# Kernel optimization log

Hardware: AMD Instinct MI355X
Metric: run time of the kernel (lower is better)

The kernel has to match this reference:

```python
"""One inference step (DEPTH layers) of a hybrid decoder trunk serving a prompt group and a sample group with the same weights.

Trunk: even layers = parallel head groups of a multi-scale causal pooling mixer (A) and a chunked causal spatial-gating MLP (B) behind one combined input projection and one output projection; odd layers = short gated convolution mixer (C). Every mixer branch carries its own SiLU gate path (Mamba-style widening, no separate channel mixer). Every layer then cross-attends (4 heads) into 256 memory tokens. Pre-RMSNorm, plain residual adds, final RMSNorm. No positional encoding (all mixers are position-aware by construction).

Inputs:
  x_prompt    (BATCH, SEQ, D_MODEL)          prompt tokens, positions 0..SEQ-1
  x_sample    (DEC_BATCH, DEC_SEQ, D_MODEL)  new tokens at positions PAST_LEN..PAST_LEN+DEC_SEQ-1
  mem_prompt  (BATCH, N_MEM, D_MODEL)        memory tokens of the prompt group
  state_pool  (N_EVEN, DEC_BATCH, POOL_CTX, W_A)   last 15 pooling-input rows per even layer
  state_conv  (N_ODD, DEC_BATCH, CONV_CTX, W_C)    last 2 convolution-input rows per odd layer
  cache_mem_k (DEPTH, DEC_BATCH, N_MEM, XA_HEADS, XA_HD)  memory keys per layer
  cache_mem_v (DEPTH, DEC_BATCH, N_MEM, XA_HEADS, XA_HD)  memory values per layer
  followed by the weights.
N_EVEN = (DEPTH + 1) // 2, N_ODD = DEPTH // 2.

Output tuple:
  y_prompt          (BATCH, SEQ, D_MODEL)
  y_sample          (DEC_BATCH, DEC_SEQ, D_MODEL)
  new_pool_prompt   (N_EVEN, BATCH, POOL_CTX, W_A)
  new_pool_sample   (N_EVEN, DEC_BATCH, POOL_CTX, W_A)
  new_conv_prompt   (N_ODD, BATCH, CONV_CTX, W_C)
  new_conv_sample   (N_ODD, DEC_BATCH, CONV_CTX, W_C)
  new_sgu_v_sample  (N_EVEN, DEC_BATCH, DEC_SEQ, W_B)   normalised v rows opening the new 128-chunk
  new_mem_k_prompt  (DEPTH, BATCH, N_MEM, XA_HEADS, XA_HD)
  new_mem_v_prompt  (DEPTH, BATCH, N_MEM, XA_HEADS, XA_HD)
"""
import jax, jax.numpy as jnp
from jax import lax

D_MODEL = 1024
BATCH = 8
SEQ = 2048
DEPTH = 4
DEC_BATCH = 128
DEC_SEQ = 1
PAST_LEN = 16384

W_A = D_MODEL
W_B = D_MODEL
W_C = 2 * D_MODEL
POOL_WINDOWS = (2, 4, 8, 16)
POOL_GROUPS = 4
POOL_GW = W_A // POOL_GROUPS
POOL_CTX = 15
SGU_GROUPS = 4
SGU_GW = W_B // SGU_GROUPS
CHUNK = 128
CONV_WIDTH = 3
CONV_CTX = CONV_WIDTH - 1
N_MEM = 256
XA_HEADS = 4
XA_HD = D_MODEL // XA_HEADS
EPS = 1e-6


def rms_norm(x, g):
    xf = x.astype(jnp.float32)
    y = xf * lax.rsqrt(jnp.mean(xf * xf, axis=-1, keepdims=True) + EPS)
    return (y * g.astype(jnp.float32)).astype(x.dtype)


def causal_multi_pool(ext, n_new, pos0):
    """ext: (b, POOL_CTX + n_new, W_A), context rows then new rows.
    Returns trailing-window mean minus the token for the n_new rows, per channel group."""
    n_ctx = ext.shape[1] - n_new
    cs = jnp.cumsum(ext.astype(jnp.float32), axis=1)
    cs = jnp.pad(cs, ((0, 0), (1, 0), (0, 0)))
    pos = pos0 + jnp.arange(n_new)
    outs = []
    for g, w in enumerate(POOL_WINDOWS):
        sl = slice(g * POOL_GW, (g + 1) * POOL_GW)
        hi = cs[:, n_ctx + 1:n_ctx + 1 + n_new, sl]
        lo = cs[:, n_ctx + 1 - w:n_ctx + 1 - w + n_new, sl]
        cnt = jnp.minimum(pos + 1, w).astype(jnp.float32)[None, :, None]
        outs.append((hi - lo) / cnt)
    mean = jnp.concatenate(outs, axis=-1)
    return (mean - ext[:, n_ctx:].astype(jnp.float32)).astype(ext.dtype)


def chunk_spatial_mix(v, w_s, b_s):
    """v: (b, L, W_B); sequence starts on a chunk boundary. Causal per-chunk position mixing per head group."""
    b, L, _ = v.shape
    n_chunks = -(-L // CHUNK)
    lp = n_chunks * CHUNK
    vp = jnp.pad(v, ((0, 0), (0, lp - L), (0, 0))).reshape(b, n_chunks, CHUNK, SGU_GROUPS, SGU_GW)
    mask = jnp.tril(jnp.ones((CHUNK, CHUNK), dtype=bool))
    w = jnp.where(mask[None], w_s, jnp.zeros_like(w_s))
    mixed = jnp.einsum('gts,bnsgc->bntgc', w, vp) + b_s.T[None, None, :, :, None]
    return mixed.reshape(b, lp, W_B)[:, :L]


def pool_sgu_mixer(h, pool_buf, pos0, w_in, pool_maps, pool_scale, sgu_w, sgu_b, sgu_g, w_out):
    """h: (b, L, D). Returns mixer output, new pooling buffer, normalised v rows."""
    b, L, _ = h.shape
    z = h @ w_in
    xa = z[..., :W_A]
    ga = z[..., W_A:2 * W_A]
    u = z[..., 2 * W_A:2 * W_A + W_B]
    v = z[..., 2 * W_A + W_B:2 * W_A + 2 * W_B]
    gb = z[..., 2 * W_A + 2 * W_B:]
    ext = jnp.concatenate([pool_buf, xa], axis=1)
    pooled = causal_multi_pool(ext, L, pos0).reshape(b, L, POOL_GROUPS, POOL_GW)
    ya = jnp.einsum('blgc,gcd->blgd', pooled, pool_maps).reshape(b, L, W_A) * pool_scale
    ya = ya * jax.nn.silu(ga)
    vn = rms_norm(v, sgu_g)
    yb = u * chunk_spatial_mix(vn, sgu_w, sgu_b) * jax.nn.silu(gb)
    out = jnp.concatenate([ya, yb], axis=-1) @ w_out
    return out, ext[:, -POOL_CTX:], vn


def short_conv_mixer(h, conv_buf, w_in, conv_w, w_out):
    """h: (b, L, D). y = W_out(B * conv3(C * x) * silu(g))."""
    L = h.shape[1]
    z = h @ w_in
    bg = z[..., :W_C]
    cg = z[..., W_C:2 * W_C]
    xc = z[..., 2 * W_C:3 * W_C]
    g = z[..., 3 * W_C:]
    ext = jnp.concatenate([conv_buf, cg * xc], axis=1)
    y = conv_w[0] * ext[:, 0:L] + conv_w[1] * ext[:, 1:L + 1] + conv_w[2] * ext[:, 2:L + 2]
    out = (bg * y * jax.nn.silu(g)) @ w_out
    return out, ext[:, -CONV_CTX:]


def memory_kv(mem, g, w_k, w_v):
    b, m, _ = mem.shape
    mn = rms_norm(mem, g)
    k = (mn @ w_k).reshape(b, m, XA_HEADS, XA_HD)
    v = (mn @ w_v).reshape(b, m, XA_HEADS, XA_HD)
    return k, v


def cross_attend(h, k, v, w_q, w_o):
    b, L, _ = h.shape
    q = (h @ w_q).reshape(b, L, XA_HEADS, XA_HD)
    s = jnp.einsum('blhd,bmhd->bhlm', q, k).astype(jnp.float32) * (XA_HD ** -0.5)
    p = jax.nn.softmax(s, axis=-1).astype(v.dtype)
    o = jnp.einsum('bhlm,bmhd->blhd', p, v).reshape(b, L, D_MODEL)
    return o @ w_o


def setup_inputs(seed: int = 0) -> dict:
    key = jax.random.key(seed)
    ks = jax.random.split(key, 26)
    n_even = (DEPTH + 1) // 2
    n_odd = DEPTH // 2

    def nrm(k, shape, scale=1.0):
        return jax.random.normal(k, shape, jnp.float32) * scale

    return {
        "x_prompt": nrm(ks[0], (BATCH, SEQ, D_MODEL)),
        "x_sample": nrm(ks[1], (DEC_BATCH, DEC_SEQ, D_MODEL)),
        "mem_prompt": nrm(ks[2], (BATCH, N_MEM, D_MODEL)),
        "state_pool": nrm(ks[3], (n_even, DEC_BATCH, POOL_CTX, W_A)),
        "state_conv": nrm(ks[4], (n_odd, DEC_BATCH, CONV_CTX, W_C)),
        "cache_mem_k": nrm(ks[5], (DEPTH, DEC_BATCH, N_MEM, XA_HEADS, XA_HD)),
        "cache_mem_v": nrm(ks[6], (DEPTH, DEC_BATCH, N_MEM, XA_HEADS, XA_HD)),
        "norm_mix_g": 1.0 + nrm(ks[7], (DEPTH, D_MODEL), 0.05),
        "norm_xattn_g": 1.0 + nrm(ks[8], (DEPTH, D_MODEL), 0.05),
        "norm_mem_g": 1.0 + nrm(ks[9], (DEPTH, D_MODEL), 0.05),
        "w_in_ab": nrm(ks[10], (n_even, D_MODEL, 2 * W_A + 3 * W_B), D_MODEL ** -0.5),
        "pool_maps": nrm(ks[11], (n_even, POOL_GROUPS, POOL_GW, POOL_GW), POOL_GW ** -0.5),
        "pool_scale": 0.5 + nrm(ks[12], (n_even, W_A), 0.05),
        "sgu_w": nrm(ks[13], (n_even, SGU_GROUPS, CHUNK, CHUNK), CHUNK ** -0.5),
        "sgu_b": 1.0 + nrm(ks[14], (n_even, SGU_GROUPS, CHUNK), 0.1),
        "sgu_g": 1.0 + nrm(ks[15], (n_even, W_B), 0.05),
        "w_out_ab": nrm(ks[16], (n_even, W_A + W_B, D_MODEL), (W_A + W_B) ** -0.5),
        "w_in_c": nrm(ks[17], (n_odd, D_MODEL, 4 * W_C), D_MODEL ** -0.5),
        "conv_w": nrm(ks[18], (n_odd, CONV_WIDTH, W_C), CONV_WIDTH ** -0.5),
        "w_out_c": nrm(ks[19], (n_odd, W_C, D_MODEL), W_C ** -0.5),
        "w_q": nrm(ks[20], (DEPTH, D_MODEL, D_MODEL), D_MODEL ** -0.5),
        "w_k": nrm(ks[21], (DEPTH, D_MODEL, D_MODEL), D_MODEL ** -0.5),
        "w_v": nrm(ks[22], (DEPTH, D_MODEL, D_MODEL), D_MODEL ** -0.5),
        "w_o": nrm(ks[23], (DEPTH, D_MODEL, D_MODEL), D_MODEL ** -0.5),
        "norm_final_g": 1.0 + nrm(ks[24], (D_MODEL,), 0.05),
    }


def reference(x_prompt, x_sample, mem_prompt, state_pool, state_conv, cache_mem_k, cache_mem_v,
              norm_mix_g, norm_xattn_g, norm_mem_g, w_in_ab, pool_maps, pool_scale, sgu_w, sgu_b,
              sgu_g, w_out_ab, w_in_c, conv_w, w_out_c, w_q, w_k, w_v, w_o, norm_final_g):
    bp = x_prompt.shape[0]
    xp, xs = x_prompt, x_sample
    pool_p, pool_s, conv_p, conv_s, vrows_s, mem_k_p, mem_v_p = [], [], [], [], [], [], []
    for i in range(DEPTH):
        j = i // 2
        hp = rms_norm(xp, norm_mix_g[i])
        hs = rms_norm(xs, norm_mix_g[i])
        if i % 2 == 0:
            prm = (w_in_ab[j], pool_maps[j], pool_scale[j], sgu_w[j], sgu_b[j], sgu_g[j], w_out_ab[j])
            zero_buf = jnp.zeros((bp, POOL_CTX, W_A), xp.dtype)
            op, buf_p, _ = pool_sgu_mixer(hp, zero_buf, 0, *prm)
            os_, buf_s, v_s = pool_sgu_mixer(hs, state_pool[j], PAST_LEN, *prm)
            pool_p.append(buf_p)
            pool_s.append(buf_s)
            vrows_s.append(v_s)
        else:
            zero_buf = jnp.zeros((bp, CONV_CTX, W_C), xp.dtype)
            op, buf_p = short_conv_mixer(hp, zero_buf, w_in_c[j], conv_w[j], w_out_c[j])
            os_, buf_s = short_conv_mixer(hs, state_conv[j], w_in_c[j], conv_w[j], w_out_c[j])
            conv_p.append(buf_p)
            conv_s.append(buf_s)
        xp = xp + op
        xs = xs + os_
        kp, vp = memory_kv(mem_prompt, norm_mem_g[i], w_k[i], w_v[i])
        mem_k_p.append(kp)
        mem_v_p.append(vp)
        xp = xp + cross_attend(rms_norm(xp, norm_xattn_g[i]), kp, vp, w_q[i], w_o[i])
        xs = xs + cross_attend(rms_norm(xs, norm_xattn_g[i]), cache_mem_k[i], cache_mem_v[i], w_q[i], w_o[i])
    y_prompt = rms_norm(xp, norm_final_g)
    y_sample = rms_norm(xs, norm_final_g)
    return (y_prompt, y_sample, jnp.stack(pool_p), jnp.stack(pool_s), jnp.stack(conv_p), jnp.stack(conv_s),
            jnp.stack(vrows_s), jnp.stack(mem_k_p), jnp.stack(mem_v_p))
```

## Files before the change

kernel.hip:

```cpp
#include <hip/hip_runtime.h>
#include <cstdio>
#include <cstdint>
#ifndef REP_MASK
#define REP_MASK 0
#endif
__device__ __forceinline__ int hw_lane() { int l; asm volatile("v_mbcnt_lo_u32_b32 %0, -1, 0\n\tv_mbcnt_hi_u32_b32 %0, -1, %0" : "=v"(l)); return l; }
namespace pg8 {
#define PG8_LAS __attribute__((address_space(3)))
typedef unsigned short bf16_t;
typedef short bf16x8 __attribute__((ext_vector_type(8)));
typedef float f32x4 __attribute__((ext_vector_type(4)));
typedef unsigned u32x4 __attribute__((ext_vector_type(4)));
constexpr int BM = 256, BK = 64, HALF = 128, HTB = HALF * BK * 2  , STAGE_BYTES = 8 * HTB, NXCD = 8, WGM = 8;

__host__ __device__ __forceinline__ int lds_byte(int r, int c) { const int st = (r >> 4) * 2 + (c >> 5), rr = r & 15, cc = c & 31, ob = rr * 64 + cc * 2; return st * 1024 + (ob ^ (((ob >> 9) & 1) << 5)); }
__host__ __device__ __forceinline__ void stage_rc(int b, int& R, int& C) { const int st = b / 1024, sb = b % 1024, swz = sb ^ (((sb >> 9) & 1) << 5); R = (st >> 1) * 16 + swz / 64; C = (st & 1) * 32 + (swz % 64) / 2; }
__host__ __device__ __forceinline__ int perm32(int rho) { const int n = rho >> 4, i = rho & 15; return 8 * (i >> 2) + 4 * n + (i & 3); }

struct Unit { int pm, pn; };
struct Gemm { const bf16_t* A; const bf16_t* Bt; int M, N, K; };

struct StaticOrder {
    int nM, nN, nwg, G, c;
    __host__ __device__ __forceinline__ void init(int M, int N, int G_, int c_) { nM = M / BM; nN = N / BM; nwg = nM * nN; G = G_; c = c_; }
    __host__ __device__ __forceinline__ bool next(int i, Unit& u) const {
        const long L = (long)i * G + c; if (L >= nwg) return false;
        int wgid = (int)L; { const int q = nwg / NXCD, r = nwg % NXCD, xcd = wgid % NXCD, off = wgid / NXCD; wgid = (xcd < r ? xcd * (q + 1) : r * (q + 1) + (xcd - r) * q) + off; }
        const int nig = WGM * nN, gid = wgid / nig, fm = gid * WGM, gsz = (nM - fm) < WGM ? (nM - fm) : WGM;
        u.pm = fm + ((wgid % nig) % gsz); u.pn = (wgid % nig) / gsz; return true;
    }
    __device__ __forceinline__ void a_ready(const Unit&) const {}
    __device__ __forceinline__ void done(const Unit&) const {}
};

typedef float f32x2cv __attribute__((ext_vector_type(2))); typedef __bf16 bf16x2cv __attribute__((ext_vector_type(2)));
__device__ __forceinline__ unsigned cvt_pk_bf16(float lo, float hi) { const f32x2cv v = {lo, hi}; return __builtin_bit_cast(unsigned, __builtin_convertvector(v, bf16x2cv)); }
template <class Epi, class Sched, bool ALIGN_EPI = false, bool SP2 = false>
__device__ __forceinline__ void gemm_phase(PG8_LAS unsigned char* lds, const Gemm g, const Sched& S, const Epi& E, const int wave_id) {
    int tid_ = (wave_id << 6) | hw_lane(); asm volatile("" : "+v"(tid_));
    const int tid = tid_, wid = __builtin_amdgcn_readfirstlane(tid >> 6), lane = tid & 63, wr = wid >> 2, wc = wid & 3, fr = lane & 15, fq = lane >> 4;
    const int K = g.K, nt = K / BK;
    unsigned voffA[2], voffB[2];
#pragma unroll
    for (int i = 0; i < 2; ++i) { int R, C; stage_rc(tid * 16 + i * 8192, R, C); const int Rb = Epi::PERM ? ((R & ~31) + perm32(R & 31)) : R;
        voffA[i] = (unsigned)(R * K + C) * 2u; voffB[i] = (unsigned)(Rb * K + C) * 2u; }
    const size_t kstep = (size_t)(BK * 2);
    const size_t hstep = (size_t)HALF * K * 2;
    const size_t tstep = 2 * hstep;
    const unsigned ldsw = (unsigned)wid * 1024u;
    const int aoff = lds_byte(wr * 64 + fr, fq * 8), boff = lds_byte(wc * 32 + fr, fq * 8);
#define PG8_SA(b, h) (((b) * 2 + (h)) * HTB)
#define PG8_SB(b, h) ((4 + (b) * 2 + (h)) * HTB)
#define PG8_STAGE(bufoff, gbase, voff) do { _Pragma("unroll") for (int _i = 0; _i < 2; ++_i) \
        __builtin_amdgcn_global_load_lds((const unsigned*)((const char*)(gbase) + (voff)[_i]), (PG8_LAS unsigned*)(lds + (bufoff) + ldsw + _i * 8192), 16, 0, 0); } while (0)
#define PG8_LDA(dst, b, h) do { _Pragma("unroll") for (int m = 0; m < 4; ++m) _Pragma("unroll") for (int k = 0; k < 2; ++k) dst[m][k] = *(const PG8_LAS bf16x8*)(lds + PG8_SA(b, h) + aoff + m * 2048 + k * 1024); } while (0)
#define PG8_LDB(dst, b, h) do { _Pragma("unroll") for (int n = 0; n < 2; ++n) _Pragma("unroll") for (int k = 0; k < 2; ++k) dst[n][k] = *(const PG8_LAS bf16x8*)(lds + PG8_SB(b, h) + boff + n * 2048 + k * 1024); } while (0)
#define PG8_MMA(ai, bj, At, Bt) do { __builtin_amdgcn_s_setprio(1); _Pragma("unroll") for (int m = 0; m < 4; ++m) _Pragma("unroll") for (int n = 0; n < 2; ++n) _Pragma("unroll") for (int k = 0; k < 2; ++k) \
        acc[ai][bj][m][n] = __builtin_amdgcn_mfma_f32_16x16x32_bf16(Bt[n][k], At[m][k], acc[ai][bj][m][n], 0, 0, 0); __builtin_amdgcn_s_setprio(0); } while (0)
#define PG8_WAIT_V(n) asm volatile("s_waitcnt vmcnt(" #n ")" ::: "memory")
#define PG8_WAIT_L(n) asm volatile("s_waitcnt lgkmcnt(" #n ")" ::: "memory")
#define PG8_BAR __builtin_amdgcn_s_barrier()
#define PG8_SCHED __builtin_amdgcn_sched_barrier(0)
    Unit cur, nxt; int ui = 0;
    if (!S.next(0, cur)) return;
    f32x4 acc[2][2][4][2];
#pragma unroll
    for (int a = 0; a < 2; ++a)
#pragma unroll
        for (int b = 0; b < 2; ++b)
#pragma unroll
            for (int m = 0; m < 4; ++m)
#pragma unroll
                for (int n = 0; n < 2; ++n) acc[a][b][m][n] = (f32x4){0.f, 0.f, 0.f, 0.f};
    bf16x8 At[4][2], B0[2][2], B1[2][2];
    const char* cA = (const char*)g.A + (size_t)cur.pm * tstep; const char* cB = (const char*)g.Bt + (size_t)cur.pn * tstep;
    S.a_ready(cur);
    if constexpr (SP2) {
        PG8_STAGE(PG8_SB(0, 0), cB, voffB); PG8_STAGE(PG8_SB(0, 1), cB + hstep, voffB); PG8_STAGE(PG8_SA(0, 0), cA, voffA); PG8_STAGE(PG8_SA(0, 1), cA + hstep, voffA);
        if (wr == 1) PG8_BAR;
        PG8_WAIT_V(2); PG8_BAR;
        PG8_STAGE(PG8_SB(1, 0), cB + kstep, voffB); PG8_STAGE(PG8_SA(1, 0), cA + kstep, voffA); PG8_STAGE(PG8_SB(1, 1), cB + hstep + kstep, voffB);
        PG8_WAIT_V(6); PG8_BAR;
    } else {
        PG8_STAGE(PG8_SB(0, 0), cB, voffB); PG8_STAGE(PG8_SA(0, 0), cA, voffA); PG8_STAGE(PG8_SB(0, 1), cB + hstep, voffB); PG8_STAGE(PG8_SA(0, 1), cA + hstep, voffA);
        if (wr == 1) PG8_BAR;
        PG8_WAIT_V(4); PG8_BAR;
        PG8_STAGE(PG8_SB(1, 0), cB + kstep, voffB); PG8_STAGE(PG8_SA(1, 0), cA + kstep, voffA); PG8_STAGE(PG8_SB(1, 1), cB + hstep + kstep, voffB);
        PG8_WAIT_V(6); PG8_BAR;
    }
    for (;;) {
        const bool has_next = S.next(ui + 1, nxt);
        const char* nA = has_next ? (const char*)g.A + (size_t)nxt.pm * tstep : cA; const char* nB = has_next ? (const char*)g.Bt + (size_t)nxt.pn * tstep : cB;
        for (int t = 0; t < nt; t += 2) {
            const bool last = (t == nt - 2);
            const char* a1 = cA + (size_t)(t + 1) * kstep;
            const char* a2 = last ? nA : cA + (size_t)(t + 2) * kstep; const char* b2 = last ? nB : cB + (size_t)(t + 2) * kstep;
            const char* a3 = a2 + kstep; const char* b3 = b2 + kstep;
            if (last && has_next) S.a_ready(nxt);
            if constexpr (SP2) {
            PG8_LDB(B0, 0, 0); PG8_LDB(B1, 0, 1); PG8_SCHED; PG8_LDA(At, 0, 0); PG8_STAGE(PG8_SA(1, 1), a1 + hstep, voffA);
            PG8_WAIT_V(8); PG8_WAIT_L(0); PG8_BAR; PG8_MMA(0, 0, At, B0); PG8_MMA(0, 1, At, B1); PG8_BAR; PG8_SCHED;
            PG8_LDA(At, 0, 1); PG8_STAGE(PG8_SB(0, 0), b2, voffB); PG8_STAGE(PG8_SB(0, 1), b2 + hstep, voffB); PG8_STAGE(PG8_SA(0, 0), a2, voffA);
            PG8_WAIT_V(8); PG8_WAIT_L(0); PG8_BAR; PG8_MMA(1, 0, At, B0); PG8_MMA(1, 1, At, B1); PG8_BAR; PG8_SCHED;
            PG8_LDB(B0, 1, 0); PG8_LDB(B1, 1, 1); PG8_SCHED; PG8_LDA(At, 1, 0); PG8_STAGE(PG8_SA(0, 1), a2 + hstep, voffA);
            PG8_WAIT_V(8); PG8_WAIT_L(0); PG8_BAR; PG8_MMA(0, 0, At, B0); PG8_MMA(0, 1, At, B1); PG8_BAR; PG8_SCHED;
            PG8_LDA(At, 1, 1); PG8_STAGE(PG8_SB(1, 0), b3, voffB); PG8_STAGE(PG8_SB(1, 1), b3 + hstep, voffB); PG8_STAGE(PG8_SA(1, 0), a3, voffA);
            PG8_WAIT_V(8); PG8_WAIT_L(0); PG8_BAR; PG8_MMA(1, 0, At, B0); PG8_MMA(1, 1, At, B1); PG8_BAR; PG8_SCHED;
            } else {
            PG8_LDB(B0, 0, 0); PG8_SCHED; PG8_LDA(At, 0, 0); PG8_STAGE(PG8_SA(1, 1), a1 + hstep, voffA);
            PG8_WAIT_L(8); PG8_BAR; PG8_WAIT_L(0); PG8_MMA(0, 0, At, B0); PG8_BAR; PG8_SCHED;
            PG8_LDB(B1, 0, 1); PG8_STAGE(PG8_SB(0, 0), b2, voffB);
            PG8_BAR; PG8_WAIT_L(0); PG8_MMA(0, 1, At, B1); PG8_BAR;
            PG8_LDA(At, 0, 1); PG8_STAGE(PG8_SA(0, 0), a2, voffA);
            PG8_BAR; PG8_WAIT_L(0); PG8_MMA(1, 0, At, B0); PG8_BAR; PG8_SCHED;
            PG8_STAGE(PG8_SB(0, 1), b2 + hstep, voffB);
            PG8_WAIT_V(6); PG8_BAR; PG8_MMA(1, 1, At, B1); PG8_BAR;
            PG8_LDB(B0, 1, 0); PG8_SCHED; PG8_LDA(At, 1, 0); PG8_STAGE(PG8_SA(0, 1), a2 + hstep, voffA);
            PG8_WAIT_L(8); PG8_BAR; PG8_WAIT_L(0); PG8_MMA(0, 0, At, B0); PG8_BAR; PG8_SCHED;
            PG8_LDB(B1, 1, 1); PG8_STAGE(PG8_SB(1, 0), b3, voffB);
            PG8_BAR; PG8_WAIT_L(0); PG8_MMA(0, 1, At, B1); PG8_BAR;
            PG8_LDA(At, 1, 1); PG8_STAGE(PG8_SA(1, 0), a3, voffA);
            PG8_BAR; PG8_WAIT_L(0); PG8_MMA(1, 0, At, B0); PG8_BAR; PG8_SCHED;
            PG8_STAGE(PG8_SB(1, 1), b3 + hstep, voffB);
            PG8_WAIT_V(6); PG8_BAR; PG8_MMA(1, 1, At, B1); PG8_BAR;
            }
        }
        if constexpr (ALIGN_EPI) { if (wr == 0) PG8_BAR; }
        if constexpr (!Epi::AFTER_DRAIN) { for (int rep_ = 0; rep_ < 1 + (Epi::REP_EPI ? 1 : 0); ++rep_) E(acc, cur, wr, wc, fr, fq); S.done(cur); }
        if (!has_next) break;
#pragma unroll
        for (int a = 0; a < 2; ++a)
#pragma unroll
            for (int b = 0; b < 2; ++b)
#pragma unroll
                for (int m = 0; m < 4; ++m)
#pragma unroll
                    for (int n = 0; n < 2; ++n) acc[a][b][m][n] = (f32x4){0.f, 0.f, 0.f, 0.f};
        cur = nxt; cA = nA; cB = nB; ++ui;
        if constexpr (ALIGN_EPI) { if (wr == 1) PG8_BAR; }
    }
    PG8_WAIT_V(0);
    if constexpr (!ALIGN_EPI) { if (wr == 0) PG8_BAR; }
    PG8_BAR;
    if constexpr (Epi::AFTER_DRAIN) { E.fused(acc, cur, wr, wc, fr, fq, lds, wid, lane); S.done(cur); }
#undef PG8_SA
#undef PG8_SB
#undef PG8_STAGE
#undef PG8_LDA
#undef PG8_LDB
#undef PG8_MMA
#undef PG8_WAIT_V
#undef PG8_WAIT_L
#undef PG8_BAR
#undef PG8_SCHED
}
}

using pg8::bf16_t; using pg8::bf16x8; using pg8::f32x4; using pg8::u32x4; using pg8::Unit; using pg8::cvt_pk_bf16;
#define GAS __attribute__((address_space(1)))
#define LAS __attribute__((address_space(3)))
typedef unsigned u32x2 __attribute__((ext_vector_type(2)));
typedef short s16x4 __attribute__((ext_vector_type(4)));
typedef GAS unsigned gu32;
#define RLX_AGENT __ATOMIC_RELAXED, __HIP_MEMORY_SCOPE_AGENT

constexpr int NWAVES = 8;
constexpr int D = 1024, MP = 16384, MS = 128, SEQ = 2048, NBATCH = 8, NMEM = 256, MMEM = 2048, DEPTH = 4;
constexpr int NAB = 5120, NC = 8192;
constexpr float EPS = 1e-6f;
constexpr float QSCALE = 0.0625f * 1.4426950408889634f;

constexpr size_t O_Y = 0, O_YS = O_Y + (size_t)MP * D, O_POOLP = O_YS + (size_t)MS * D, O_POOLS = O_POOLP + 2 * 8 * 15 * 1024,
                 O_CONVP = O_POOLS + (size_t)2 * 128 * 15 * 1024, O_CONVS = O_CONVP + 2 * 8 * 2 * 2048, O_SGUV = O_CONVS + (size_t)2 * 128 * 2 * 2048,
                 O_MEMK = O_SGUV + 2 * 128 * 1024, O_MEMV = O_MEMK + (size_t)4 * MMEM * D, O_END = O_MEMV + (size_t)4 * MMEM * D;
static_assert(O_END == 39239680, "output size");

constexpr size_t MiB = 1u << 20;
constexpr size_t WS_CTL = 0, CTL_ZERO_BYTES = 1 * MiB;
constexpr size_t WS_AB1 = 2 * MiB, WS_C1 = 22 * MiB, WS_AB2 = 54 * MiB, WS_C2 = 62 * MiB, WS_WQ = 70 * MiB, WS_WKV = 78 * MiB, WS_WO = 94 * MiB, WS_PMT = 102 * MiB;
constexpr size_t WS_XB = 104 * MiB;
constexpr size_t WS_RSQ = 137 * MiB, WS_VSQ = 138 * MiB;
constexpr size_t WS_SMALL = 139 * MiB;
constexpr size_t WS_Z = 140 * MiB;
constexpr size_t WS_A2 = 268 * MiB;
constexpr size_t WS_Q = 332 * MiB, WS_O = 364 * MiB;
constexpr size_t WS_MEMB = 396 * MiB, WS_KB = 400 * MiB, WS_VB = 416 * MiB;
constexpr size_t WS_XS = 432 * MiB, WS_SZ = 433 * MiB, WS_SA2 = 437 * MiB, WS_SQ = 438 * MiB, WS_SO = 439 * MiB, WS_SIDE = 440 * MiB  , WS_END = 444 * MiB;
constexpr int CW_BAR = 4096, CW_RANK = 8192;

constexpr int RING_BYTES = 131072, LDSCTL_OFF = RING_BYTES, MISC_OFF = LDSCTL_OFF + 320, HALO_OFF = RING_BYTES + 1024  , RSTD_OFF = HALO_OFF + 8192  , CWL_OFF = RSTD_OFF + 1024  , LDS_BYTES = 155648;

#define LDS_WAIT() asm volatile("s_waitcnt lgkmcnt(0)" ::: "memory")
#define LDS_BARRIER() asm volatile("s_waitcnt lgkmcnt(0)\n\ts_barrier" ::: "memory")

#define XB_TMO      128
#define XB_XCNT(j)  (256  + 64 * (j))
#define XB_XSUB(j)  (1280 + 64 * (j))
#define XB_XGEN(j)  (2304 + 64 * (j))
#define XB_TOP      3328
#define XB_TOPGEN   3392
#define XCD_BAR_WORDS 3456
#define XB_SPIN_CAP (1u << 18)

__device__ __forceinline__ unsigned xb_ld(unsigned* p)              { return __hip_atomic_load(p, __ATOMIC_RELAXED, __HIP_MEMORY_SCOPE_AGENT); }
__device__ __forceinline__ unsigned xb_add(unsigned* p, unsigned v) { return __hip_atomic_fetch_add(p, v, __ATOMIC_RELAXED, __HIP_MEMORY_SCOPE_AGENT); }
__device__ __forceinline__ unsigned xb_xcc_id() { return (unsigned)__builtin_amdgcn_s_getreg((3 << 11) | 20) & 0xFu; }
#define XB_SPIN(cond, bar) do { unsigned _sp = 0; while (cond) { __builtin_amdgcn_s_sleep(1); \
    if ((++_sp & 255u) == 0u) { if (xb_ld(&(bar)[XB_TMO])) break; if (_sp > XB_SPIN_CAP) { atomicAdd(&(bar)[XB_TMO], 1u); break; } } } } while (0)

struct XcdBarrier {
    int wave;
    unsigned* bar; unsigned x;
    volatile LAS unsigned* st;
};

__device__ __forceinline__ XcdBarrier xcd_barrier_post(unsigned* bar, volatile LAS unsigned* st, int wave) {
    XcdBarrier b; b.wave = wave; b.bar = bar; b.x = xb_xcc_id(); b.st = st;
    if (b.wave == 0 && hw_lane() == 0) (void)xb_add(&bar[XB_XCNT(b.x)], 1u);
    return b;
}
__device__ __forceinline__ void xcd_barrier_complete(unsigned* bar, unsigned x, unsigned& nloc, unsigned& nx) {
    const unsigned G = gridDim.x * gridDim.y * gridDim.z;
    unsigned sum, cnt, mine, sp = 0u;
    for (;;) {
        sum = 0u; cnt = 0u; mine = 0u;
#pragma unroll
        for (unsigned j = 0; j < 16; ++j) { const unsigned c = xb_ld(&bar[XB_XCNT(j)]); sum += c; cnt += (c > 0u) ? 1u : 0u; mine = (j == x) ? c : mine; }
        if (sum == G) break;
        __builtin_amdgcn_s_sleep(1);
        if ((++sp & 255u) == 0u) { if (xb_ld(&bar[XB_TMO])) break; if (sp > XB_SPIN_CAP) { atomicAdd(&bar[XB_TMO], 1u); break; } }
    }
    nloc = mine > 0u ? mine : 1u; nx = cnt > 0u ? cnt : 1u;
}

__device__ __forceinline__ void xcd_barrier(const XcdBarrier& b) {
    asm volatile("s_waitcnt vmcnt(0)" ::: "memory");
    __syncthreads();
    if (b.wave == 0 && hw_lane() == 0) {
        unsigned* bar = b.bar;
        __builtin_amdgcn_s_waitcnt(0);
        unsigned nloc = b.st[0], nx = b.st[1];
        if (nloc == 0u) { xcd_barrier_complete(bar, b.x, nloc, nx); b.st[0] = nloc; b.st[1] = nx; }
        const unsigned old = xb_add(&bar[XB_XSUB(b.x)], 1u);
        const unsigned gen = old / nloc;
        if (old + 1u == (gen + 1u) * nloc) {
            __builtin_amdgcn_fence(__ATOMIC_RELEASE, "agent");
            asm volatile("s_waitcnt vmcnt(0)" ::: "memory");
            const unsigned og = xb_add(&bar[XB_TOP], 1u);
            const unsigned tg = og / nx;
            if (og + 1u == (tg + 1u) * nx) xb_add(&bar[XB_TOPGEN], 1u);
            else XB_SPIN(xb_ld(&bar[XB_TOPGEN]) == tg, bar);
            __builtin_amdgcn_fence(__ATOMIC_ACQUIRE, "agent");
            xb_add(&bar[XB_XGEN(b.x)], 1u);
            asm volatile("s_waitcnt vmcnt(0)" ::: "memory");
        } else {
            XB_SPIN(xb_ld(&bar[XB_XGEN(b.x)]) == gen, bar);
            __builtin_amdgcn_fence(__ATOMIC_ACQUIRE, "agent");
            asm volatile("s_waitcnt vmcnt(0)" ::: "memory");
        }
    }
    __syncthreads();
}

typedef const float* fptr_t;
typedef __attribute__((address_space(4))) const fptr_t* in_tab_t;
struct Frame {
    LAS unsigned char* lds;
    int tid, lane, wave, G, bx, vid;
    in_tab_t in;
    float* out;
    unsigned char* ws;
};
__device__ __forceinline__ unsigned long long uni64(unsigned long long v) { const unsigned lo = __builtin_amdgcn_readfirstlane((unsigned)v), hi = __builtin_amdgcn_readfirstlane((unsigned)(v >> 32)); return ((unsigned long long)hi << 32) | lo; }
__device__ __forceinline__ Frame launder(const Frame& F0) {
    Frame F = F0;
    int wv_ = __builtin_amdgcn_readfirstlane(F0.wave);
    int ln_ = hw_lane();
    int g_ = __builtin_amdgcn_readfirstlane(F0.G), b_ = __builtin_amdgcn_readfirstlane(F0.bx), v_ = __builtin_amdgcn_readfirstlane(F0.vid);
    unsigned long long w_ = uni64((unsigned long long)F0.ws), o_ = uni64((unsigned long long)F0.out), i_ = uni64((unsigned long long)F0.in);
    asm volatile("" : "+v"(ln_), "+s"(wv_), "+s"(g_), "+s"(b_), "+s"(v_), "+s"(w_), "+s"(o_), "+s"(i_));
    F.tid = (wv_ << 6) | ln_; F.G = g_; F.bx = b_; F.vid = v_; F.ws = (unsigned char*)(GAS unsigned char*)w_; F.out = (float*)(GAS float*)o_; F.in = (in_tab_t)i_;
    F.lane = ln_; F.wave = wv_;
    return F;
}
#define FIN(k) ((const float*)(const GAS float*)(F.in[k]))


__device__ __forceinline__ float shx(float v, int mask, int lane) { return __builtin_bit_cast(float, __builtin_amdgcn_ds_bpermute((lane ^ mask) << 2, __builtin_bit_cast(int, v))); }
__device__ __forceinline__ float wave_sum(float v, int lane) {
#pragma unroll
    for (int o = 1; o < 64; o <<= 1) v += shx(v, o, lane);
    return v;
}
__device__ __forceinline__ float silu_f(float x) { return x * __builtin_amdgcn_rcpf(1.f + __builtin_amdgcn_exp2f(-1.4426950408889634f * x)); }
__device__ __forceinline__ f32x4 silu4(f32x4 v) { return (f32x4){silu_f(v[0]), silu_f(v[1]), silu_f(v[2]), silu_f(v[3])}; }
__device__ __forceinline__ float dot4(f32x4 a, f32x4 b) { return (a[0] * b[0] + a[1] * b[1]) + (a[2] * b[2] + a[3] * b[3]); }
__device__ __forceinline__ u32x4 pack8(f32x4 a, f32x4 b) { u32x4 w; w.x = cvt_pk_bf16(a[0], a[1]); w.y = cvt_pk_bf16(a[2], a[3]); w.z = cvt_pk_bf16(b[0], b[1]); w.w = cvt_pk_bf16(b[2], b[3]); return w; }
__device__ __forceinline__ u32x2 pack4(f32x4 a) { u32x2 w; w.x = cvt_pk_bf16(a[0], a[1]); w.y = cvt_pk_bf16(a[2], a[3]); return w; }
__device__ __forceinline__ float bflo(unsigned w) { return __uint_as_float(w << 16); }
__device__ __forceinline__ float bfhi(unsigned w) { return __uint_as_float(w & 0xffff0000u); }
__device__ __forceinline__ void unpack8(u32x4 w, f32x4& a, f32x4& b) { a = (f32x4){bflo(w.x), bfhi(w.x), bflo(w.y), bfhi(w.y)}; b = (f32x4){bflo(w.z), bfhi(w.z), bflo(w.w), bfhi(w.w)}; }
__device__ __forceinline__ f32x4 unpack4(u32x2 w) { return (f32x4){bflo(w.x), bfhi(w.x), bflo(w.y), bfhi(w.y)}; }
__device__ __forceinline__ float rstd16(const float* p) {
    const f32x4 a = ((const f32x4*)p)[0], b = ((const f32x4*)p)[1], c = ((const f32x4*)p)[2], d = ((const f32x4*)p)[3];
    const f32x4 s = (a + b) + (c + d);
    return rsqrtf(((s[0] + s[1]) + (s[2] + s[3])) * (1.0f / D) + EPS);
}
__device__ __forceinline__ float rstd32(const float* p) {
    f32x4 s = ((const f32x4*)p)[0];
#pragma unroll
    for (int i = 1; i < 8; ++i) s += ((const f32x4*)p)[i];
    return rsqrtf(((s[0] + s[1]) + (s[2] + s[3])) * (1.0f / D) + EPS);
}
__host__ __device__ __forceinline__ int src_even(int n) {
    const int tile = n >> 8, o = n & 255;
    if (tile < 8) return n;
    if (tile < 12) return 3072 + (n - 2048);
    const int cb = tile - 12;
    return o < 128 ? 2048 + 128 * cb + o : 4096 + 128 * cb + (o - 128);
}
__host__ __device__ __forceinline__ int src_odd(int n) {
    const int pn = n >> 8, p = n & 255, q = ((p >> 7) << 1) | ((p >> 2) & 1), ch = 64 * pn + 16 * ((p >> 5) & 3) + 4 * ((p >> 3) & 3) + (p & 3);
    const int base = q == 0 ? 2048 : (q == 1 ? 4096 : (q == 2 ? 0 : 6144));
    return base + ch;
}

__device__ __forceinline__ void rstd_table(const float* rsq, int pm, LAS float* tab, int tid) {
    if (tid < 256) tab[tid] = rstd16(rsq + ((size_t)pm * 256 + tid) * 16);
    LDS_BARRIER();
}
struct EpiG1Even {
    static constexpr bool PERM = true, AFTER_DRAIN = false, REP_EPI = (REP_MASK >> 12) & 1;
    const float* rsq; bf16_t* Z; float* vsq; float* pool_out; LAS const float* rtab; int pm0;
    __device__ __forceinline__ void operator()(const f32x4 (&acc)[2][2][4][2], const Unit& u, int wr, int wc, int fr_, int fq_) const {
        int fr = fr_, fq = fq_; asm volatile("" : "+v"(fr), "+v"(fq));
        const int tile = u.pn, cw = wc * 32 + 8 * fq;
#pragma unroll
        for (int ai = 0; ai < 2; ++ai)
#pragma unroll
            for (int m = 0; m < 4; ++m) {
                const int row = u.pm * 256 + ai * 128 + wr * 64 + m * 16 + fr;
                const float rs = u.pm == pm0 ? rtab[ai * 128 + wr * 64 + m * 16 + fr] : rstd16(rsq + (size_t)row * 16);
                if (tile < 12) {
                    const int kind = tile >> 2;
                    bf16_t* dst = Z + (size_t)kind * MP * D + (size_t)row * D + (tile & 3) * 256 + cw;
                    float ss = 0.f;
#pragma unroll
                    for (int bj = 0; bj < 2; ++bj) {
                        f32x4 v0 = acc[ai][bj][m][0] * rs, v1 = acc[ai][bj][m][1] * rs;
                        if (kind == 1) { v0 = silu4(v0); v1 = silu4(v1); }
                        if (kind == 2) ss += dot4(v0, v0) + dot4(v1, v1);
                        *(u32x4*)(dst + bj * 128) = pack8(v0, v1);
                        if (kind == 0 && (row & 2047) >= 2033) {
                            float* po = pool_out + ((size_t)(row >> 11) * 15 + ((row & 2047) - 2033)) * 1024 + (tile & 3) * 256 + bj * 128 + cw;
                            *(f32x4*)po = v0; *(f32x4*)(po + 4) = v1;
                        }
                    }
                    if (kind == 2) { ss += shx(ss, 16, 16 * fq + fr); ss += shx(ss, 32, 16 * fq + fr); if (fq == 0) vsq[(size_t)row * 16 + (tile - 8) * 4 + wc] = ss; }
                } else {
                    const int cb = tile - 12;
                    bf16_t* dst = Z + (size_t)3 * MP * D + (size_t)row * D + cb * 128 + cw;
                    const f32x4 u0 = acc[ai][0][m][0] * rs, u1 = acc[ai][0][m][1] * rs, g0 = acc[ai][1][m][0] * rs, g1 = acc[ai][1][m][1] * rs;
                    *(u32x4*)dst = pack8(u0 * silu4(g0), u1 * silu4(g1));
                }
            }
    }
};
__device__ __forceinline__ float dpp_shr1(float old, float v) { return __builtin_bit_cast(float, __builtin_amdgcn_update_dpp(__builtin_bit_cast(int, old), __builtin_bit_cast(int, v), 0x111, 0xf, 0xf, false)); }
__device__ __forceinline__ float dpp_shr2(float old, float v) { return __builtin_bit_cast(float, __builtin_amdgcn_update_dpp(__builtin_bit_cast(int, old), __builtin_bit_cast(int, v), 0x112, 0xf, 0xf, false)); }
struct EpiG1Odd {
    static constexpr bool PERM = true, AFTER_DRAIN = false, REP_EPI = false;
    const float* rsq; bf16_t* A2; const float* cw; float* conv_out; float* side; LAS float* halo; LAS const float* rtab; int pm0; LAS const float* cwl; int pn0;
    __device__ __forceinline__ void operator()(const f32x4 (&acc)[2][2][4][2], const Unit& u, int wr, int wc, int fr_, int fq_) const {
        int fr = fr_, fq = fq_; asm volatile("" : "+v"(fr), "+v"(fq));
        const int chl = wc * 16 + 4 * fq, ch = u.pn * 64 + chl;
        f32x4 w0, w1, w2;
        { const int ui = (u.pn - pn0) >> 2;
          if (u.pm == pm0 && ui >= 0 && ui < 8 && ((u.pn - pn0) & 3) == 0) { w0 = *(const LAS f32x4*)(cwl + (ui * 3 + 0) * 64 + chl); w1 = *(const LAS f32x4*)(cwl + (ui * 3 + 1) * 64 + chl); w2 = *(const LAS f32x4*)(cwl + (ui * 3 + 2) * 64 + chl); }
          else { w0 = *(const f32x4*)(cw + ch); w1 = *(const f32x4*)(cw + 2048 + ch); w2 = *(const f32x4*)(cw + 4096 + ch); } }
        f32x4 e[2][4]; float rsv[2][4];
#pragma unroll
        for (int ai = 0; ai < 2; ++ai)
#pragma unroll
            for (int m = 0; m < 4; ++m) {
                const int rb = 8 * ai + 4 * wr + m, row = u.pm * 256 + 16 * rb + fr;
                const float rs = u.pm == pm0 ? rtab[16 * rb + fr] : rstd16(rsq + (size_t)row * 16); rsv[ai][m] = rs;
                e[ai][m] = (acc[ai][0][m][0] * rs) * (acc[ai][0][m][1] * rs);
                if (fr >= 14) *(LAS f32x4*)(halo + (rb * 2 + (fr - 14)) * 64 + chl) = e[ai][m];
                if (m & 1) asm volatile("" ::: "memory");
            }
        asm volatile("s_waitcnt lgkmcnt(0)" ::: "memory"); __builtin_amdgcn_s_barrier(); asm volatile("" ::: "memory");
        float* sd = side + (size_t)u.pm * 6 * 2048 + ch;
#pragma unroll
        for (int ai = 0; ai < 2; ++ai)
#pragma unroll
            for (int m = 0; m < 4; ++m) {
                const int rb = 8 * ai + 4 * wr + m, row = u.pm * 256 + 16 * rb + fr;
                const float rs = rsv[ai][m];
                const f32x4 sg = (acc[ai][1][m][0] * rs) * silu4(acc[ai][1][m][1] * rs);
                f32x4 h0 = (f32x4){0.f, 0.f, 0.f, 0.f}, h1 = h0;
                if (rb > 0) { h0 = *(const LAS f32x4*)(halo + ((rb - 1) * 2 + 0) * 64 + chl); h1 = *(const LAS f32x4*)(halo + ((rb - 1) * 2 + 1) * 64 + chl); }
                const f32x4 hx = fr == 0 ? h0 : h1, ev = e[ai][m];
                f32x4 e1, e2;
#pragma unroll
                for (int k = 0; k < 4; ++k) { e1[k] = dpp_shr1(h1[k], ev[k]); e2[k] = dpp_shr2(hx[k], ev[k]); }
                const f32x4 a = sg * (w0 * e2 + w1 * e1 + w2 * ev);
                const bool top = (rb == 0 && fr < 2);
                if (!(top && (u.pm & 7) != 0)) *(u32x2*)(A2 + (size_t)row * 2048 + ch) = pack4(a);
                if (top) { *(f32x4*)(sd + fr * 2048) = ev; *(f32x4*)(sd + (4 + fr) * 2048) = sg; }
                if (rb == 15 && fr >= 14) {
                    *(f32x4*)(sd + (2 + fr - 14) * 2048) = ev;
                    if ((u.pm & 7) == 7) *(f32x4*)(conv_out + ((size_t)(u.pm >> 3) * 2 + (fr - 14)) * 2048 + ch) = ev;
                }
            }
    }
};
__device__ __forceinline__ void conv_fixup(const float* side, const float* cw, bf16_t* A2, int pm, int tid) {
    if ((pm & 7) == 0) return;
    const int ch = 4 * tid;
    const float* sp = side + (size_t)(pm - 1) * 6 * 2048 + ch; const float* sc = side + (size_t)pm * 6 * 2048 + ch;
    const f32x4 em2 = *(const f32x4*)(sp + 2 * 2048), em1 = *(const f32x4*)(sp + 3 * 2048), e0 = *(const f32x4*)sc, e1 = *(const f32x4*)(sc + 2048), s0 = *(const f32x4*)(sc + 4 * 2048), s1 = *(const f32x4*)(sc + 5 * 2048);
    const f32x4 w0 = *(const f32x4*)(cw + ch), w1 = *(const f32x4*)(cw + 2048 + ch), w2 = *(const f32x4*)(cw + 4096 + ch);
    *(u32x2*)(A2 + (size_t)(pm * 256) * 2048 + ch) = pack4(s0 * (w0 * em2 + w1 * em1 + w2 * e0));
    *(u32x2*)(A2 + (size_t)(pm * 256 + 1) * 2048 + ch) = pack4(s1 * (w0 * em1 + w1 * e0 + w2 * e1));
}
struct EpiRes {
    static constexpr bool PERM = true, AFTER_DRAIN = false, REP_EPI = false;
    bf16_t* xb; float* rsq;
    __device__ __forceinline__ void operator()(const f32x4 (&acc)[2][2][4][2], const Unit& u, int wr, int wc, int fr_, int fq_) const {
        int fr = fr_, fq = fq_; asm volatile("" : "+v"(fr), "+v"(fq));
        const int cw = wc * 32 + 8 * fq;
#pragma unroll
        for (int ai = 0; ai < 2; ++ai) {
            u32x4 old[4][2];
#pragma unroll
            for (int m = 0; m < 4; ++m)
#pragma unroll
                for (int bj = 0; bj < 2; ++bj) old[m][bj] = *(const u32x4*)(xb + (size_t)(u.pm * 256 + ai * 128 + wr * 64 + m * 16 + fr) * D + u.pn * 256 + bj * 128 + cw);
#pragma unroll
            for (int m = 0; m < 4; ++m) {
                const int row = u.pm * 256 + ai * 128 + wr * 64 + m * 16 + fr;
                float ss = 0.f;
#pragma unroll
                for (int bj = 0; bj < 2; ++bj) {
                    f32x4 b0, b1; unpack8(old[m][bj], b0, b1);
                    const u32x4 wv = pack8(b0 + acc[ai][bj][m][0], b1 + acc[ai][bj][m][1]);
                    *(u32x4*)(xb + (size_t)row * D + u.pn * 256 + bj * 128 + cw) = wv;
                    f32x4 r0, r1; unpack8(wv, r0, r1);
                    ss += dot4(r0, r0) + dot4(r1, r1);
                }
                ss += shx(ss, 16, 16 * fq + fr); ss += shx(ss, 32, 16 * fq + fr);
                if (fq == 0) rsq[(size_t)row * 16 + u.pn * 4 + wc] = ss;
            }
        }
    }
};
struct EpiProbe {
    static constexpr bool PERM = true, AFTER_DRAIN = false, REP_EPI = false;
    bf16_t* O; int ldc;
    __device__ __forceinline__ void operator()(const f32x4 (&acc)[2][2][4][2], const Unit& u, int wr, int wc, int fr_, int fq_) const {
        int fr = fr_, fq = fq_; asm volatile("" : "+v"(fr), "+v"(fq));
        const int cw = wc * 32 + 8 * fq;
#pragma unroll
        for (int ai = 0; ai < 2; ++ai)
#pragma unroll
            for (int m = 0; m < 4; ++m) {
                const int row = u.pm * 256 + ai * 128 + wr * 64 + m * 16 + fr;
#pragma unroll
                for (int bj = 0; bj < 2; ++bj) *(u32x4*)(O + (size_t)row * ldc + u.pn * 256 + bj * 128 + cw) = pack8(acc[ai][bj][m][0], acc[ai][bj][m][1]);
            }
    }
};
struct EpiQ {
    static constexpr bool PERM = true, AFTER_DRAIN = false, REP_EPI = false;
    const float* rsq; bf16_t* Q; LAS const float* rtab; int pm0;
    __device__ __forceinline__ void operator()(const f32x4 (&acc)[2][2][4][2], const Unit& u, int wr, int wc, int fr_, int fq_) const {
        int fr = fr_, fq = fq_; asm volatile("" : "+v"(fr), "+v"(fq));
        const int cw = wc * 32 + 8 * fq;
#pragma unroll
        for (int ai = 0; ai < 2; ++ai)
#pragma unroll
            for (int m = 0; m < 4; ++m) {
                const int row = u.pm * 256 + ai * 128 + wr * 64 + m * 16 + fr;
                const float rs = u.pm == pm0 ? rtab[ai * 128 + wr * 64 + m * 16 + fr] : rstd16(rsq + (size_t)row * 16);
#pragma unroll
                for (int bj = 0; bj < 2; ++bj) *(u32x4*)(Q + (size_t)row * D + u.pn * 256 + bj * 128 + cw) = pack8(acc[ai][bj][m][0] * rs, acc[ai][bj][m][1] * rs);
            }
    }
};
struct EpiMemKV {
    static constexpr bool PERM = true, AFTER_DRAIN = false, REP_EPI = false;
    const float* rstdm; float* outk; float* outv; bf16_t* kb; bf16_t* vb;
    __device__ __forceinline__ void operator()(const f32x4 (&acc)[2][2][4][2], const Unit& u, int wr, int wc, int fr_, int fq_) const {
        int fr = fr_, fq = fq_; asm volatile("" : "+v"(fr), "+v"(fq));
        const int layer = u.pn >> 3, isv = (u.pn >> 2) & 1, cw = (u.pn & 3) * 256 + wc * 32 + 8 * fq;
        float* of = (isv ? outv : outk) + (size_t)layer * MMEM * D; bf16_t* ob = (isv ? vb : kb) + (size_t)layer * MMEM * D;
#pragma unroll
        for (int ai = 0; ai < 2; ++ai)
#pragma unroll
            for (int m = 0; m < 4; ++m) {
                const int row = u.pm * 256 + ai * 128 + wr * 64 + m * 16 + fr;
                const float rs = rstdm[row];
#pragma unroll
                for (int bj = 0; bj < 2; ++bj) {
                    const size_t off = (size_t)row * D + bj * 128 + cw;
                    const f32x4 v0 = acc[ai][bj][m][0] * rs, v1 = acc[ai][bj][m][1] * rs;
                    *(f32x4*)(of + off) = v0; *(f32x4*)(of + off + 4) = v1;
                    *(u32x4*)(ob + off) = pack8(v0, v1);
                }
            }
    }
};

__device__ __forceinline__ void p0_tr_item(const float* W, int ldw, int k0, int srccol, const float* gk, float sc, bf16_t* WT, int K, int dstn0, LAS float* scr, int lane) {
    float v[32];
    const int c = lane & 7;
    f32x4 g0 = (f32x4){sc, sc, sc, sc}, g1 = g0;
    if (gk) { g0 = *(const f32x4*)(gk + k0 + 8 * c) * sc; g1 = *(const f32x4*)(gk + k0 + 8 * c + 4) * sc; }
    const float* wp = W + (size_t)(k0 + (lane >> 5)) * ldw + srccol;
#pragma unroll
    for (int i = 0; i < 32; ++i) v[i] = wp[(size_t)(2 * i) * ldw];
#pragma unroll
    for (int i = 0; i < 32; ++i) scr[(2 * i + (lane >> 5)) * 33 + (lane & 31)] = v[i];
    LDS_WAIT(); asm volatile("" ::: "memory");
#pragma unroll
    for (int jj = 0; jj < 4; ++jj) {
        const int n = (lane >> 3) + 8 * jj; const LAS float* s = scr + (8 * c) * 33 + n;
        u32x4 o; o.x = cvt_pk_bf16(s[0 * 33] * g0[0], s[1 * 33] * g0[1]); o.y = cvt_pk_bf16(s[2 * 33] * g0[2], s[3 * 33] * g0[3]); o.z = cvt_pk_bf16(s[4 * 33] * g1[0], s[5 * 33] * g1[1]); o.w = cvt_pk_bf16(s[6 * 33] * g1[2], s[7 * 33] * g1[3]);
        *(u32x4*)(WT + (size_t)(dstn0 + n) * K + k0 + 8 * c) = o;
    }
    LDS_WAIT(); asm volatile("" ::: "memory");
}
__device__ __forceinline__ void p0_tr_matrix(const float* W, int ldw, int K, int Nd, const float* gk, float sc, bf16_t* WT, int perm, int r, LAS float* scr, int lane) {
    const int nblk = Nd / 32, kb = r / nblk, nb = r % nblk, dstn0 = 32 * nb, dn = dstn0 + (lane & 31);
    const int srccol = perm == 0 ? dn : (perm == 1 ? src_even(dn) : src_odd(dn));
    p0_tr_item(W, ldw, 64 * kb, srccol, gk, sc, WT, K, dstn0, scr, lane);
}
__device__ __forceinline__ float p0_row(const float* src, bf16_t* dst, float* copy, int lane) {
    const f32x4* xr = (const f32x4*)src + lane;
    f32x4 v[4]; float s = 0.f;
#pragma unroll
    for (int jj = 0; jj < 4; ++jj) { v[jj] = xr[64 * jj]; s += dot4(v[jj], v[jj]); }
    s = wave_sum(s, lane);
    u32x2* o8 = (u32x2*)dst + lane;
#pragma unroll
    for (int jj = 0; jj < 4; ++jj) o8[64 * jj] = pack4(v[jj]);
    if (copy) {
#pragma unroll
        for (int jj = 0; jj < 4; ++jj) ((f32x4*)copy + lane)[64 * jj] = v[jj];
    }
    return s;
}
__device__ __forceinline__ void p0_prologue(Frame& F0) {
    Frame F = launder(F0);
    LAS float* scr = (LAS float*)(F.lds + F.wave * 16384);
    const int gw = F.bx * NWAVES + F.wave, NGW = F.G * NWAVES, lane = F.lane;
    constexpr int I_AB1 = 16 * (NAB / 32), I_C1 = 16 * (NC / 32), I_2 = 32 * 32, I_SQ = 16 * 32, I_PM = 4 * 8;
    constexpr int NITEMS = 2 * I_AB1 + 2 * I_C1 + 4 * I_2 + 16 * I_SQ + 8 * I_PM;
    for (int it = gw; it < NITEMS; it += NGW) {
        int r = it;
        if (r < 2 * I_AB1) { const int jj = r / I_AB1; p0_tr_matrix(FIN(10) + (size_t)jj * D * NAB, NAB, D, NAB, FIN(7) + 2 * jj * D, 1.f, ((bf16_t*)(F.ws + WS_AB1)) + (size_t)jj * NAB * D, 1, r % I_AB1, scr, lane); continue; } r -= 2 * I_AB1;
        if (r < 2 * I_C1) { const int jj = r / I_C1; p0_tr_matrix(FIN(17) + (size_t)jj * D * NC, NC, D, NC, FIN(7) + (2 * jj + 1) * D, 1.f, ((bf16_t*)(F.ws + WS_C1)) + (size_t)jj * NC * D, 2, r % I_C1, scr, lane); continue; } r -= 2 * I_C1;
        if (r < 2 * I_2) { const int jj = r / I_2; p0_tr_matrix(FIN(16) + (size_t)jj * 2048 * D, D, 2048, D, nullptr, 1.f, ((bf16_t*)(F.ws + WS_AB2)) + (size_t)jj * D * 2048, 0, r % I_2, scr, lane); continue; } r -= 2 * I_2;
        if (r < 2 * I_2) { const int jj = r / I_2; p0_tr_matrix(FIN(19) + (size_t)jj * 2048 * D, D, 2048, D, nullptr, 1.f, ((bf16_t*)(F.ws + WS_C2)) + (size_t)jj * D * 2048, 0, r % I_2, scr, lane); continue; } r -= 2 * I_2;
        if (r < 4 * I_SQ) { const int l = r / I_SQ; p0_tr_matrix(FIN(20) + (size_t)l * D * D, D, D, D, FIN(8) + l * D, QSCALE, ((bf16_t*)(F.ws + WS_WQ)) + (size_t)l * D * D, 0, r % I_SQ, scr, lane); continue; } r -= 4 * I_SQ;
        if (r < 4 * I_SQ) { const int l = r / I_SQ; p0_tr_matrix(FIN(21) + (size_t)l * D * D, D, D, D, FIN(9) + l * D, 1.f, ((bf16_t*)(F.ws + WS_WKV)) + (size_t)(2 * l) * D * D, 0, r % I_SQ, scr, lane); continue; } r -= 4 * I_SQ;
        if (r < 4 * I_SQ) { const int l = r / I_SQ; p0_tr_matrix(FIN(22) + (size_t)l * D * D, D, D, D, FIN(9) + l * D, 1.f, ((bf16_t*)(F.ws + WS_WKV)) + (size_t)(2 * l + 1) * D * D, 0, r % I_SQ, scr, lane); continue; } r -= 4 * I_SQ;
        if (r < 4 * I_SQ) { const int l = r / I_SQ; p0_tr_matrix(FIN(23) + (size_t)l * D * D, D, D, D, nullptr, 1.f, ((bf16_t*)(F.ws + WS_WO)) + (size_t)l * D * D, 0, r % I_SQ, scr, lane); continue; } r -= 4 * I_SQ;
        { const int jg = r / I_PM; p0_tr_matrix(FIN(11) + (size_t)jg * 65536, 256, 256, 256, nullptr, 1.f, ((bf16_t*)(F.ws + WS_PMT)) + (size_t)jg * 65536, 0, r % I_PM, scr, lane); }
    }
    for (int m = gw; m < MP + MS + MMEM; m += NGW) {
        if (m < MP) {
            const float s = p0_row(FIN(0) + (size_t)m * D, ((bf16_t*)(F.ws + WS_XB)) + (size_t)m * D, nullptr, lane);
            if (lane < 16) ((float*)(F.ws + WS_RSQ))[(size_t)m * 16 + lane] = lane == 0 ? s : 0.f;
        } else if (m < MP + MS) {
            const int b = m - MP;
            const float s = p0_row(FIN(1) + (size_t)b * D, ((bf16_t*)(F.ws + WS_XB)) + (size_t)m * D, ((float*)(F.ws + WS_XS)) + (size_t)b * D, lane);
            if (lane < 32) ((float*)(F.ws + WS_SMALL))[b * 32 + lane] = lane == 0 ? s : 0.f;
        } else {
            const int t = m - MP - MS;
            const float s = p0_row(FIN(2) + (size_t)t * D, ((bf16_t*)(F.ws + WS_MEMB)) + (size_t)t * D, nullptr, lane);
            if (lane == 0) ((float*)(F.ws + WS_SMALL + 65536))[t] = rsqrtf(s * (1.0f / D) + EPS);
        }
    }
}

__device__ __forceinline__ bf16x8 tr_frag(LAS unsigned char* p0, LAS unsigned char* p1) {
    const s16x4 lo = __builtin_amdgcn_ds_read_tr16_b64_v4i16((LAS s16x4*)p0);
    const s16x4 hi = __builtin_amdgcn_ds_read_tr16_b64_v4i16((LAS s16x4*)p1);
    return (bf16x8){lo[0], lo[1], lo[2], lo[3], hi[0], hi[1], hi[2], hi[3]};
}
#define MFMA16(a, b, c) __builtin_amdgcn_mfma_f32_16x16x32_bf16((a), (b), (c), 0, 0, 0)

constexpr int SGU_AS = 0, SGU_VS = 34816, SGU_RV = 34816 + 67584;
__device__ __forceinline__ void sgu_chunk(Frame& F0, int j, int n) {
    Frame F = launder(F0);
    LAS unsigned char* lds = F.lds;
    const int tid = F.tid, lane = F.lane, w = F.wave, fr = lane & 15, fq = lane >> 4, row0 = n * 128;
    LAS float* rvs = (LAS float*)(lds + SGU_RV);
    if (tid < 128) rvs[tid] = rstd16(((float*)(F.ws + WS_VSQ)) + (size_t)(row0 + tid) * 16);
    const bf16_t* ZV = ((bf16_t*)(F.ws + WS_Z)) + (size_t)2 * MP * D + (size_t)row0 * D;
    const bf16_t* ZUG = ((bf16_t*)(F.ws + WS_Z)) + (size_t)3 * MP * D + (size_t)row0 * D;
    bf16_t* A2 = ((bf16_t*)(F.ws + WS_A2)) + (size_t)row0 * 2048 + 1024;
    const unsigned voff = (unsigned)(tid >> 5) * (D * 2) + (unsigned)(tid & 31) * 16u;
    const unsigned woff = (unsigned)(tid >> 4) * 512u + (unsigned)(tid & 15) * 32u;
    const int wt_t = tid >> 4, wt_s0 = (tid & 15) * 8;
    const unsigned aoff = (unsigned)(tid >> 5) * 4096u + (unsigned)(tid & 31) * 16u;
    u32x4 vt[8]; f32x4 wt[8];
#define SGU_LOAD(g_) do { const char* vb_ = (const char*)(ZV + (g_) * 256); const char* wb_ = (const char*)(FIN(13) + (size_t)(j * 4 + (g_)) * 16384); \
        _Pragma("unroll") for (int i_ = 0; i_ < 8; ++i_) vt[i_] = *(const u32x4*)(vb_ + (size_t)(16 * i_) * D * 2 + voff); \
        _Pragma("unroll") for (int i_ = 0; i_ < 4; ++i_) { wt[2 * i_] = *(const f32x4*)(wb_ + (size_t)(32 * i_) * 512 + woff); wt[2 * i_ + 1] = *(const f32x4*)(wb_ + (size_t)(32 * i_) * 512 + woff + 16); } } while (0)
    SGU_LOAD(0);
    LDS_BARRIER();
#pragma unroll 1
    for (int g = 0; g < 4; ++g) {
#pragma unroll
        for (int i = 0; i < 8; ++i) *(LAS u32x4*)(lds + SGU_VS + ((tid >> 5) + 16 * i) * 528 + (tid & 31) * 16) = vt[i];
#pragma unroll
        for (int i = 0; i < 4; ++i) {
            const int t = wt_t + 32 * i; float v[8];
#pragma unroll
            for (int e = 0; e < 4; ++e) { v[e] = (wt_s0 + e <= t) ? wt[2 * i][e] * rvs[wt_s0 + e] : 0.f; v[4 + e] = (wt_s0 + 4 + e <= t) ? wt[2 * i + 1][e] * rvs[wt_s0 + 4 + e] : 0.f; }
            u32x4 o; o.x = cvt_pk_bf16(v[0], v[1]); o.y = cvt_pk_bf16(v[2], v[3]); o.z = cvt_pk_bf16(v[4], v[5]); o.w = cvt_pk_bf16(v[6], v[7]);
            *(LAS u32x4*)(lds + SGU_AS + t * 272 + wt_s0 * 2) = o;
        }
        LDS_BARRIER();
        if (g < 3) SGU_LOAD(g + 1);
        const int cg = g * 256 + 32 * w + 4 * fq;
        const unsigned lo_in = (unsigned)fr * (D * 2) + (unsigned)(32 * w + 4 * fq) * 2u, lo_out = (unsigned)fr * 4096u + (unsigned)(32 * w + 4 * fq) * 2u;
        u32x2 ugr[2][8];
#pragma unroll
        for (int nt = 0; nt < 2; ++nt)
#pragma unroll
            for (int mt = 0; mt < 8; ++mt) ugr[nt][mt] = *(const u32x2*)((const char*)(ZUG + (size_t)(16 * mt) * D + g * 256 + 16 * nt) + lo_in);
        f32x4 acc[8][2];
#pragma unroll
        for (int mt = 0; mt < 8; ++mt) { acc[mt][0] = (f32x4){0.f, 0.f, 0.f, 0.f}; acc[mt][1] = (f32x4){0.f, 0.f, 0.f, 0.f}; }
#pragma unroll
        for (int ks = 0; ks < 4; ++ks) {
            bf16x8 Bf[2];
#pragma unroll
            for (int nt = 0; nt < 2; ++nt) {
                LAS unsigned char* p = lds + SGU_VS + (32 * ks + 8 * fq + (fr >> 2)) * 528 + (32 * w + 16 * nt + 4 * (fr & 3)) * 2;
                Bf[nt] = tr_frag(p, p + 4 * 528);
            }
#pragma unroll
            for (int mt = 0; mt < 8; ++mt) {
                if (32 * ks <= 16 * mt + 15) {
                    const bf16x8 Af = *(LAS bf16x8*)(lds + SGU_AS + (16 * mt + fr) * 272 + (32 * ks + 8 * fq) * 2);
                    acc[mt][0] = MFMA16(Bf[0], Af, acc[mt][0]); acc[mt][1] = MFMA16(Bf[1], Af, acc[mt][1]);
                }
            }
        }
#pragma unroll
        for (int nt = 0; nt < 2; ++nt) {
            const int c = cg + 16 * nt;
            const f32x4 gg = *(const f32x4*)(FIN(15) + j * 1024 + c);
#pragma unroll
            for (int mt = 0; mt < 8; ++mt) {
                const int t = 16 * mt + fr;
                const float bb = FIN(14)[(j * 4 + g) * 128 + t];
                *(u32x2*)((char*)(A2 + (size_t)(16 * mt) * 2048 + g * 256 + 16 * nt) + lo_out) = pack4(unpack4(ugr[nt][mt]) * (acc[mt][nt] * gg + bb));
            }
        }
        LDS_BARRIER();
    }
#undef SGU_LOAD
}
template <int WIN> __device__ __forceinline__ void pool_load(const bf16_t* xau  , unsigned lo  , int pos0, u32x4 (&xr)[WIN + 7]) {
#pragma unroll
    for (int i = 0; i < WIN + 7; ++i) { const int rr = i - (WIN - 1); xr[i] = (u32x4){0u, 0u, 0u, 0u}; if (pos0 + rr >= 0) xr[i] = *(const u32x4*)((const char*)(xau + (ptrdiff_t)rr * D) + lo); }
}
template <int WIN> __device__ __forceinline__ void pool_build(const u32x4 (&xr)[WIN + 7], int pos0, LAS unsigned char* dst  ) {
    f32x4 S0 = (f32x4){0.f, 0.f, 0.f, 0.f}, S1 = S0;
#pragma unroll
    for (int i = 0; i < WIN - 1; ++i) { f32x4 a, b; unpack8(xr[i], a, b); S0 += a; S1 += b; }
#pragma unroll
    for (int r = 0; r < 8; ++r) {
        f32x4 a, b; unpack8(xr[WIN - 1 + r], a, b); S0 += a; S1 += b;
        const int cnt = (pos0 + r + 1) < WIN ? (pos0 + r + 1) : WIN; const float ic = 1.0f / (float)cnt;
        *(LAS u32x4*)(dst + r * 528) = pack8(S0 * ic - a, S1 * ic - b);
        f32x4 c, d; unpack8(xr[r], c, d); S0 -= c; S1 -= d;
    }
}
__device__ __forceinline__ void pool_mma_epi(Frame& F, int j, int g, int row0, const bf16_t* ZSGA, bf16_t* A2, LAS unsigned char* lds, int w, int fr, int fq) {
    const int cg = g * 256 + 32 * w + 4 * fq;
    const unsigned lo_in = (unsigned)fr * (D * 2) + (unsigned)(32 * w + 4 * fq) * 2u, lo_out = (unsigned)fr * 4096u + (unsigned)(32 * w + 4 * fq) * 2u, lo_pm = (unsigned)(32 * w + fr) * 512u + (unsigned)fq * 16u;
    u32x2 sgr[2][8];
#pragma unroll
    for (int nt = 0; nt < 2; ++nt)
#pragma unroll
        for (int mt = 0; mt < 8; ++mt) sgr[nt][mt] = *(const u32x2*)((const char*)(ZSGA + (size_t)(16 * mt) * D + g * 256 + 16 * nt) + lo_in);
    f32x4 acc[8][2];
#pragma unroll
    for (int mt = 0; mt < 8; ++mt) { acc[mt][0] = (f32x4){0.f, 0.f, 0.f, 0.f}; acc[mt][1] = (f32x4){0.f, 0.f, 0.f, 0.f}; }
    const bf16_t* pm = ((bf16_t*)(F.ws + WS_PMT)) + (size_t)(j * 4 + g) * 65536;
#pragma unroll
    for (int ks = 0; ks < 8; ++ks) {
        const bf16x8 B0 = *(const bf16x8*)((const char*)(pm + 32 * ks) + lo_pm), B1 = *(const bf16x8*)((const char*)(pm + 16 * 256 + 32 * ks) + lo_pm);
#pragma unroll
        for (int mt = 0; mt < 8; ++mt) {
            const bf16x8 Af = *(LAS bf16x8*)(lds + (16 * mt + fr) * 528 + (32 * ks + 8 * fq) * 2);
            acc[mt][0] = MFMA16(B0, Af, acc[mt][0]); acc[mt][1] = MFMA16(B1, Af, acc[mt][1]);
        }
    }
#pragma unroll
    for (int nt = 0; nt < 2; ++nt) {
        const int c = cg + 16 * nt;
        const f32x4 ps = *(const f32x4*)(FIN(12) + j * 1024 + c);
#pragma unroll
        for (int mt = 0; mt < 8; ++mt) *(u32x2*)((char*)(A2 + (size_t)(16 * mt) * 2048 + g * 256 + 16 * nt) + lo_out) = pack4(acc[mt][nt] * ps * unpack4(sgr[nt][mt]));
    }
}
__device__ __forceinline__ void pool_chunk(Frame& F0, int j, int n) {
    Frame F = launder(F0);
    LAS unsigned char* lds = F.lds;
    const int tid = F.tid, lane = F.lane, w = F.wave, fr = lane & 15, fq = lane >> 4, row0 = n * 128;
    const int cb = tid & 31, t0 = (tid >> 5) * 8, pos0 = (row0 & 2047) + t0;
    const bf16_t* xa = ((bf16_t*)(F.ws + WS_Z)) + (size_t)row0 * D; const unsigned xlo = (unsigned)(t0 * D + cb * 8) * 2u;
    const bf16_t* ZSGA = ((bf16_t*)(F.ws + WS_Z)) + (size_t)1 * MP * D + (size_t)row0 * D;
    bf16_t* A2 = ((bf16_t*)(F.ws + WS_A2)) + (size_t)row0 * 2048;
    LAS unsigned char* dst = lds + t0 * 528 + cb * 16;
    u32x4 x0[2 + 7]; pool_load<2>(xa, xlo, pos0, x0);
    pool_build<2>(x0, pos0, dst); LDS_BARRIER();
    u32x4 x1[4 + 7]; pool_load<4>(xa + 256, xlo, pos0, x1);
    pool_mma_epi(F, j, 0, row0, ZSGA, A2, lds, w, fr, fq); LDS_BARRIER();
    pool_build<4>(x1, pos0, dst); LDS_BARRIER();
    u32x4 x2[8 + 7]; pool_load<8>(xa + 512, xlo, pos0, x2);
    pool_mma_epi(F, j, 1, row0, ZSGA, A2, lds, w, fr, fq); LDS_BARRIER();
    pool_build<8>(x2, pos0, dst); LDS_BARRIER();
    pool_mma_epi(F, j, 2, row0, ZSGA, A2, lds, w, fr, fq); LDS_BARRIER();
    u32x4 x3[16 + 7]; pool_load<16>(xa + 768, xlo, pos0, x3);
    pool_build<16>(x3, pos0, dst); LDS_BARRIER();
    pool_mma_epi(F, j, 3, row0, ZSGA, A2, lds, w, fr, fq); LDS_BARRIER();
}
constexpr int ATT_SLOT = 64 * 528;
__device__ __forceinline__ void attn_prompt(Frame& F0, int layer) {
    Frame F = launder(F0);
    LAS unsigned char* lds = F.lds;
    const int tid = F.tid, lane = F.lane, w = F.wave, fr = lane & 15, fq = lane >> 4;
    const bf16_t* Kl = ((bf16_t*)(F.ws + WS_KB)) + (size_t)layer * MMEM * D; const bf16_t* Vl = ((bf16_t*)(F.ws + WS_VB)) + (size_t)layer * MMEM * D;
    for (int unit = F.bx; unit < 512; unit += F.G) {
        const int bh = unit >> 4, b = bh >> 2, h = bh & 3, qb = unit & 15;
        const size_t rowq = (size_t)b * SEQ + qb * 128 + 16 * w + fr;
        bf16x8 Qf[8];
#pragma unroll
        for (int ks = 0; ks < 8; ++ks) Qf[ks] = *(const bf16x8*)(((bf16_t*)(F.ws + WS_Q)) + rowq * D + h * 256 + 32 * ks + 8 * fq);
        const bf16_t* kbase = Kl + (size_t)(b * 256) * D + h * 256; const bf16_t* vbase = Vl + (size_t)(b * 256) * D + h * 256;
        u32x4 st[4];
#define ATT_GLOAD(c) do { const bf16_t* src_ = ((c) < 4 ? kbase : vbase) + (size_t)(64 * ((c) & 3)) * D; _Pragma("unroll") for (int i_ = 0; i_ < 4; ++i_) { const int idx_ = tid + 512 * i_; st[i_] = *(const u32x4*)(src_ + (size_t)(idx_ >> 5) * D + (idx_ & 31) * 8); } } while (0)
#define ATT_LSTORE(slot) do { _Pragma("unroll") for (int i_ = 0; i_ < 4; ++i_) { const int idx_ = tid + 512 * i_; *(LAS u32x4*)(lds + (slot) * ATT_SLOT + (idx_ >> 5) * 528 + (idx_ & 31) * 16) = st[i_]; } } while (0)
        f32x4 S[16], Oa[16]; bf16x8 Pf[8]; float inv = 0.f;
#pragma unroll
        for (int i = 0; i < 16; ++i) { S[i] = (f32x4){0.f, 0.f, 0.f, 0.f}; Oa[i] = (f32x4){0.f, 0.f, 0.f, 0.f}; }
        ATT_GLOAD(0); ATT_LSTORE(0); __syncthreads();
#pragma unroll
        for (int c = 0; c < 8; ++c) {
            if (c < 7) ATT_GLOAD(c + 1);
            LAS unsigned char* slot = lds + (c & 1) * ATT_SLOT;
            if (c < 4) {
#pragma unroll
                for (int ml = 0; ml < 4; ++ml)
#pragma unroll
                    for (int ks = 0; ks < 8; ++ks) {
                        const bf16x8 Kf = *(LAS bf16x8*)(slot + (16 * ml + fr) * 528 + (32 * ks + 8 * fq) * 2);
                        S[4 * c + ml] = MFMA16(Kf, Qf[ks], S[4 * c + ml]);
                    }
                if (c == 3) {
                    float mx = S[0][0];
#pragma unroll
                    for (int i = 0; i < 16; ++i) { mx = fmaxf(mx, fmaxf(fmaxf(S[i][0], S[i][1]), fmaxf(S[i][2], S[i][3]))); }
                    mx = fmaxf(mx, shx(mx, 16, lane)); mx = fmaxf(mx, shx(mx, 32, lane));
                    float sum = 0.f;
#pragma unroll
                    for (int i = 0; i < 16; ++i) {
#pragma unroll
                        for (int e = 0; e < 4; ++e) { S[i][e] = __builtin_amdgcn_exp2f(S[i][e] - mx); sum += S[i][e]; }
                    }
                    sum += shx(sum, 16, lane); sum += shx(sum, 32, lane);
                    inv = 1.0f / sum;
#pragma unroll
                    for (int a = 0; a < 8; ++a) {
                        u32x4 pw; pw.x = cvt_pk_bf16(S[2 * a][0], S[2 * a][1]); pw.y = cvt_pk_bf16(S[2 * a][2], S[2 * a][3]); pw.z = cvt_pk_bf16(S[2 * a + 1][0], S[2 * a + 1][1]); pw.w = cvt_pk_bf16(S[2 * a + 1][2], S[2 * a + 1][3]);
                        Pf[a] = __builtin_bit_cast(bf16x8, pw);
                    }
                }
            } else {
#pragma unroll
                for (int al = 0; al < 2; ++al)
#pragma unroll
                    for (int dt = 0; dt < 16; ++dt) {
                        LAS unsigned char* p = slot + (32 * al + 4 * fq + (fr >> 2)) * 528 + (16 * dt + 4 * (fr & 3)) * 2;
                        const bf16x8 Vf = tr_frag(p, p + 16 * 528);
                        Oa[dt] = MFMA16(Vf, Pf[2 * (c - 4) + al], Oa[dt]);
                    }
            }
            if (c < 7) ATT_LSTORE((c + 1) & 1);
            __syncthreads();
        }
#pragma unroll
        for (int dt = 0; dt < 16; ++dt) *(u32x2*)(((bf16_t*)(F.ws + WS_O)) + rowq * D + h * 256 + 16 * dt + 4 * fq) = pack4(Oa[dt] * inv);
#undef ATT_GLOAD
#undef ATT_LSTORE
    }
}

template <class Epi>
__device__ __forceinline__ void skinny_gemm(Frame& F0, const bf16_t* A, const bf16_t* Bt, int N, int K, const Epi& E) {
    Frame F = launder(F0);
    LAS unsigned char* lds = F.lds;
    const int tid = F.tid, lane = F.lane, w = F.wave, fr = lane & 15, fq = lane >> 4;
    const int nstrips = N / 32, kslice = K / 8, nks = kslice / 32;
    for (int strip = F.bx; strip < nstrips; strip += F.G) {
        f32x4 acc[8][2];
#pragma unroll
        for (int mt = 0; mt < 8; ++mt) { acc[mt][0] = (f32x4){0.f, 0.f, 0.f, 0.f}; acc[mt][1] = (f32x4){0.f, 0.f, 0.f, 0.f}; }
        const bf16_t* ap = A + (size_t)fr * K + w * kslice + 8 * fq; const bf16_t* bp = Bt + (size_t)(strip * 32 + fr) * K + w * kslice + 8 * fq;
        for (int kb = 0; kb < nks; kb += 4) {
            bf16x8 Bf[4][2], Af[4][8];
#pragma unroll
            for (int k4 = 0; k4 < 4; ++k4) {
                Bf[k4][0] = *(const bf16x8*)(bp + 32 * (kb + k4)); Bf[k4][1] = *(const bf16x8*)(bp + (size_t)16 * K + 32 * (kb + k4));
#pragma unroll
                for (int mt = 0; mt < 8; ++mt) Af[k4][mt] = *(const bf16x8*)(ap + (size_t)(16 * mt) * K + 32 * (kb + k4));
            }
#pragma unroll
            for (int k4 = 0; k4 < 4; ++k4)
#pragma unroll
                for (int mt = 0; mt < 8; ++mt) { acc[mt][0] = MFMA16(Bf[k4][0], Af[k4][mt], acc[mt][0]); acc[mt][1] = MFMA16(Bf[k4][1], Af[k4][mt], acc[mt][1]); }
        }
#pragma unroll
        for (int mt = 0; mt < 8; ++mt)
#pragma unroll
            for (int nt = 0; nt < 2; ++nt) *(LAS f32x4*)(lds + ((size_t)((w * 128 + 16 * mt + fr) * 32 + 16 * nt + 4 * fq)) * 4) = acc[mt][nt];
        __syncthreads();
        const int row = tid >> 2, cq = tid & 3;
        f32x4 s0 = (f32x4){0.f, 0.f, 0.f, 0.f}, s1 = s0;
#pragma unroll
        for (int ww = 0; ww < 8; ++ww) { const LAS f32x4* p = (const LAS f32x4*)(lds + ((size_t)((ww * 128 + row) * 32 + 8 * cq)) * 4); s0 += p[0]; s1 += p[1]; }
        E(row, strip, strip * 32 + 8 * cq, s0, s1);
        __syncthreads();
    }
}
struct SEpiZ {
    const float* rsqs; float* SZ; int ldz, mode;
    __device__ __forceinline__ void operator()(int row, int strip, int col, f32x4 s0, f32x4 s1) const {
        const float rs = rstd32(rsqs + row * 32); const int oc0 = mode == 0 ? src_even(col) : src_odd(col), oc1 = mode == 0 ? src_even(col + 4) : src_odd(col + 4);
        float* p = SZ + (size_t)row * ldz; *(f32x4*)(p + oc0) = s0 * rs; *(f32x4*)(p + oc1) = s1 * rs;
    }
};
struct SEpiRes {
    float* xs; bf16_t* xb; float* rsqs;
    __device__ __forceinline__ void operator()(int row, int strip, int col, f32x4 s0, f32x4 s1) const {
        float* p = xs + (size_t)row * D + col; const f32x4 o0 = *(const f32x4*)p + s0, o1 = *(const f32x4*)(p + 4) + s1;
        *(f32x4*)p = o0; *(f32x4*)(p + 4) = o1; *(u32x4*)(xb + (size_t)row * D + col) = pack8(o0, o1);
        const int ln = ((row & 15) << 2) | ((col >> 3) & 3);
        float ss = dot4(o0, o0) + dot4(o1, o1); ss += shx(ss, 1, ln); ss += shx(ss, 2, ln);
        if ((col & 31) == 0) rsqs[row * 32 + strip] = ss;
    }
};
struct SEpiQ {
    const float* rsqs; float* SQ;
    __device__ __forceinline__ void operator()(int row, int strip, int col, f32x4 s0, f32x4 s1) const {
        const float rs = rstd32(rsqs + row * 32); float* p = SQ + (size_t)row * D + col; *(f32x4*)p = s0 * rs; *(f32x4*)(p + 4) = s1 * rs;
    }
};
__device__ __forceinline__ void sample_mix_even(Frame& F0, int j, int b) {
    Frame F = launder(F0);
    LAS float* pl = (LAS float*)F.lds; LAS float* red = pl + 1024;
    const int tid = F.tid, lane = F.lane, w = F.wave;
    const float* z = ((float*)(F.ws + WS_SZ)) + (size_t)b * 8192;
    float vv[2], ss = 0.f;
#pragma unroll
    for (int k = 0; k < 2; ++k) { vv[k] = z[3072 + tid + 512 * k]; ss += vv[k] * vv[k]; }
    ss = wave_sum(ss, lane); if (lane == 0) red[w] = ss;
#pragma unroll
    for (int k = 0; k < 2; ++k) {
        const int c = tid + 512 * k, g = c >> 8, win = 2 << g; const float xa = z[c];
        const float* st = FIN(3) + ((size_t)(j * 128 + b) * 15) * 1024 + c;
        float s = xa; for (int r = 16 - win; r < 15; ++r) s += st[(size_t)r * 1024];
        pl[c] = s / (float)win - xa;
        float* po = F.out + O_POOLS + ((size_t)(j * 128 + b) * 15) * 1024 + c;
        for (int r = 0; r < 14; ++r) po[(size_t)r * 1024] = st[(size_t)(r + 1) * 1024];
        po[(size_t)14 * 1024] = xa;
    }
    __syncthreads();
    float tot = 0.f;
#pragma unroll
    for (int i = 0; i < 8; ++i) tot += red[i];
    const float rv = rsqrtf(tot * (1.0f / D) + EPS);
#pragma unroll
    for (int k = 0; k < 2; ++k) {
        const int d = tid + 512 * k, g = d >> 8, dd = d & 255;
        const bf16_t* pm = ((bf16_t*)(F.ws + WS_PMT)) + (size_t)(j * 4 + g) * 65536 + (size_t)dd * 256; const LAS float* pg = pl + g * 256;
        float a = 0.f;
#pragma unroll
        for (int hb = 0; hb < 2; ++hb) {
            u32x4 pr[16];
#pragma unroll
            for (int i = 0; i < 16; ++i) pr[i] = *(const u32x4*)(pm + hb * 128 + i * 8);
#pragma unroll
            for (int i = 0; i < 16; ++i) { f32x4 p0, p1; unpack8(pr[i], p0, p1); const LAS float* q = pg + hb * 128 + i * 8; a += dot4(p0, *(const LAS f32x4*)q) + dot4(p1, *(const LAS f32x4*)(q + 4)); }
        }
        const float ya = a * FIN(12)[j * 1024 + d] * silu_f(z[1024 + d]);
        const float vn = vv[k] * rv * FIN(15)[j * 1024 + d];
        F.out[O_SGUV + (size_t)(j * 128 + b) * 1024 + d] = vn;
        const float mixed = FIN(13)[(size_t)(j * 4 + g) * 16384] * vn + FIN(14)[(j * 4 + g) * 128];
        const float yb = z[2048 + d] * mixed * silu_f(z[4096 + d]);
        ((bf16_t*)(F.ws + WS_SA2))[(size_t)b * 2048 + d] = (bf16_t)(cvt_pk_bf16(ya, 0.f) & 0xffffu); ((bf16_t*)(F.ws + WS_SA2))[(size_t)b * 2048 + 1024 + d] = (bf16_t)(cvt_pk_bf16(yb, 0.f) & 0xffffu);
    }
    __syncthreads();
}
__device__ __forceinline__ void sample_conv_odd(Frame& F0, int j, int b) {
    Frame F = launder(F0);
    const int tid = F.tid;
    const float* z = ((float*)(F.ws + WS_SZ)) + (size_t)b * 8192;
    const float* cw = FIN(18) + (size_t)j * 3 * 2048;
#pragma unroll
    for (int k = 0; k < 4; ++k) {
        const int c = tid + 512 * k;
        const float e = z[2048 + c] * z[4096 + c];
        const float s0 = FIN(4)[((size_t)(j * 128 + b) * 2 + 0) * 2048 + c], s1 = FIN(4)[((size_t)(j * 128 + b) * 2 + 1) * 2048 + c];
        const float y = cw[c] * s0 + cw[2048 + c] * s1 + cw[4096 + c] * e;
        ((bf16_t*)(F.ws + WS_SA2))[(size_t)b * 2048 + c] = (bf16_t)(cvt_pk_bf16(z[c] * y * silu_f(z[6144 + c]), 0.f) & 0xffffu);
        float* po = F.out + O_CONVS + ((size_t)(j * 128 + b) * 2) * 2048 + c; po[0] = s1; po[2048] = e;
    }
}
__device__ __forceinline__ void attn_sample(Frame& F0, int layer) {
    Frame F = launder(F0);
    LAS float* sc = (LAS float*)F.lds;
    LAS float* red = sc + 512;
    const int tid = F.tid, lane = F.lane, w = F.wave;
    for (int item = F.bx; item < 256; item += F.G) {
        const int b = item >> 1, hp = item & 1;
        const float* qp = ((float*)(F.ws + WS_SQ)) + (size_t)b * D + hp * 512;
        const f32x4 q0 = *(const f32x4*)(qp + 4 * lane), q1 = *(const f32x4*)(qp + 256 + 4 * lane);
        const float* kp = FIN(5) + ((size_t)(layer * 128 + b) * 256) * 1024 + hp * 512 + 4 * lane;
        const float* vp = FIN(6) + ((size_t)(layer * 128 + b) * 256) * 1024 + hp * 512 + 4 * lane;
#pragma unroll 8
        for (int mi = 0; mi < 32; ++mi) {
            const int m = 32 * w + mi;
            const f32x4 k0 = __builtin_nontemporal_load((const f32x4*)(kp + (size_t)m * 1024)), k1 = __builtin_nontemporal_load((const f32x4*)(kp + (size_t)m * 1024 + 256));
            const float d0 = wave_sum(dot4(k0, q0), lane), d1 = wave_sum(dot4(k1, q1), lane);
            if (lane == 0) { sc[m] = d0; sc[256 + m] = d1; }
        }
        __syncthreads();
        float p0[4], p1[4], mx0 = -INFINITY, mx1 = -INFINITY;
#pragma unroll
        for (int i = 0; i < 4; ++i) { p0[i] = sc[lane + 64 * i]; p1[i] = sc[256 + lane + 64 * i]; mx0 = fmaxf(mx0, p0[i]); mx1 = fmaxf(mx1, p1[i]); }
#pragma unroll
        for (int o = 1; o < 64; o <<= 1) { mx0 = fmaxf(mx0, shx(mx0, o, lane)); mx1 = fmaxf(mx1, shx(mx1, o, lane)); }
        float sm0 = 0.f, sm1 = 0.f;
#pragma unroll
        for (int i = 0; i < 4; ++i) { p0[i] = __builtin_amdgcn_exp2f(p0[i] - mx0); p1[i] = __builtin_amdgcn_exp2f(p1[i] - mx1); sm0 += p0[i]; sm1 += p1[i]; }
        sm0 = wave_sum(sm0, lane); sm1 = wave_sum(sm1, lane);
        const float i0 = 1.0f / sm0, i1 = 1.0f / sm1;
        __syncthreads();
        if (w == 0) {
#pragma unroll
            for (int i = 0; i < 4; ++i) { sc[lane + 64 * i] = p0[i] * i0; sc[256 + lane + 64 * i] = p1[i] * i1; }
        }
        __syncthreads();
        f32x4 a0 = (f32x4){0.f, 0.f, 0.f, 0.f}, a1 = a0;
#pragma unroll 8
        for (int mi = 0; mi < 32; ++mi) {
            const int m = 32 * w + mi;
            const f32x4 v0 = __builtin_nontemporal_load((const f32x4*)(vp + (size_t)m * 1024)), v1 = __builtin_nontemporal_load((const f32x4*)(vp + (size_t)m * 1024 + 256));
            a0 += v0 * sc[m]; a1 += v1 * sc[256 + m];
        }
        *(LAS f32x4*)(red + w * 512 + 4 * lane) = a0; *(LAS f32x4*)(red + w * 512 + 256 + 4 * lane) = a1;
        __syncthreads();
        {
            float o = 0.f;
#pragma unroll
            for (int ww = 0; ww < 8; ++ww) o += red[ww * 512 + tid];
            ((bf16_t*)(F.ws + WS_SO))[(size_t)b * D + hp * 512 + tid] = (bf16_t)(cvt_pk_bf16(o, 0.f) & 0xffffu);
        }
        __syncthreads();
    }
}
#define dpp_mov(v, ctrl, row_mask) __builtin_bit_cast(float, __builtin_amdgcn_update_dpp(0, __builtin_bit_cast(int, (float)(v)), (ctrl), (row_mask), 0xf, false))
__device__ __forceinline__ float wave_sum_dpp(float x) {
    x += dpp_mov(x, 0xB1, 0xf);
    x += dpp_mov(x, 0x4E, 0xf);
    x += dpp_mov(x, 0x141, 0xf);
    x += dpp_mov(x, 0x140, 0xf);
    x += dpp_mov(x, 0x142, 0xa);
    x += dpp_mov(x, 0x143, 0xc);
    return x;
}
constexpr int FA_SC = 69632, FA_RED = 71680;
__device__ __forceinline__ void attn_fused(Frame& F0, int layer) {
    Frame F = launder(F0);
    LAS unsigned char* lds = F.lds;
    const int tid = F.tid, lane = F.lane, w = F.wave, fr = lane & 15, fq = lane >> 4;
    const bf16_t* Kl = ((bf16_t*)(F.ws + WS_KB)) + (size_t)layer * MMEM * D; const bf16_t* Vl = ((bf16_t*)(F.ws + WS_VB)) + (size_t)layer * MMEM * D;
    LAS float* sc = (LAS float*)(lds + FA_SC); LAS float* red = (LAS float*)(lds + FA_RED);
    const int sb = F.bx >> 1, hp = F.bx & 1;
    const float* qp = ((float*)(F.ws + WS_SQ)) + (size_t)sb * D + hp * 512;
    const f32x4 q0 = *(const f32x4*)(qp + 4 * lane), q1 = *(const f32x4*)(qp + 256 + 4 * lane);
    const float* kp = FIN(5) + ((size_t)(layer * 128 + sb) * 256 + 4 * w) * 1024 + hp * 512;
    const float* vp = FIN(6) + ((size_t)(layer * 128 + sb) * 256 + 4 * w) * 1024 + hp * 512;
    const unsigned lo16 = (unsigned)lane * 16u;
    f32x4 sv[8]; f32x4 a0 = (f32x4){0.f, 0.f, 0.f, 0.f}, a1 = a0; float mx0 = 0.f, mx1 = 0.f, iv0 = 0.f, iv1 = 0.f;
#define FA_SLOAD(base, slice) do { unsigned long long pu_ = uni64((unsigned long long)((base) + (size_t)(32 * (slice)) * 1024)); asm volatile("" : "+s"(pu_)); const char* pc_ = (const char*)(const GAS char*)pu_; \
        _Pragma("unroll") for (int r_ = 0; r_ < 4; ++r_) { sv[2 * r_] = __builtin_nontemporal_load((const f32x4*)(pc_ + r_ * 4096 + lo16)); sv[2 * r_ + 1] = __builtin_nontemporal_load((const f32x4*)(pc_ + r_ * 4096 + 1024 + lo16)); } } while (0)
    FA_SLOAD(kp, 0);
#pragma unroll 1
    for (int ui = 0; ui < 2; ++ui) {
        const int unit = F.bx + 256 * ui;
        const int bh = unit >> 4, b = bh >> 2, h = bh & 3, qb = unit & 15;
        const size_t rowq = (size_t)b * SEQ + qb * 128 + 16 * w + fr;
        bf16x8 Qf[8];
#pragma unroll
        for (int ks = 0; ks < 8; ++ks) Qf[ks] = *(const bf16x8*)(((bf16_t*)(F.ws + WS_Q)) + rowq * D + h * 256 + 32 * ks + 8 * fq);
        const bf16_t* kbase = Kl + (size_t)(b * 256) * D + h * 256; const bf16_t* vbase = Vl + (size_t)(b * 256) * D + h * 256;
        u32x4 st[4];
        const unsigned goff = (unsigned)(tid >> 5) * (D * 2) + (unsigned)(tid & 31) * 16u, loff = (unsigned)(tid >> 5) * 528u + (unsigned)(tid & 31) * 16u;
#define ATT_GLOAD(c) do { unsigned long long pu_ = uni64((unsigned long long)(((c) < 4 ? kbase : vbase) + (size_t)(64 * ((c) & 3)) * D)); asm volatile("" : "+s"(pu_)); const char* pc_ = (const char*)(const GAS char*)pu_; \
        _Pragma("unroll") for (int i_ = 0; i_ < 4; ++i_) st[i_] = *(const u32x4*)(pc_ + (size_t)(16 * i_) * D * 2 + goff); } while (0)
#define ATT_LSTORE(slot) do { _Pragma("unroll") for (int i_ = 0; i_ < 4; ++i_) *(LAS u32x4*)(lds + (slot) * ATT_SLOT + 16 * i_ * 528 + loff) = st[i_]; } while (0)
        f32x4 S[16], Oa[16]; bf16x8 Pf[8]; float inv = 0.f;
        const f32x4 zero4 = (f32x4){0.f, 0.f, 0.f, 0.f};
        if (ui == 1) {
            float p0[4], p1[4]; mx0 = -INFINITY; mx1 = -INFINITY;
#pragma unroll
            for (int i = 0; i < 4; ++i) { p0[i] = sc[lane + 64 * i]; p1[i] = sc[256 + lane + 64 * i]; mx0 = fmaxf(mx0, p0[i]); mx1 = fmaxf(mx1, p1[i]); }
#pragma unroll
            for (int o = 1; o < 64; o <<= 1) { mx0 = fmaxf(mx0, shx(mx0, o, lane)); mx1 = fmaxf(mx1, shx(mx1, o, lane)); }
            float sm0 = 0.f, sm1 = 0.f;
#pragma unroll
            for (int i = 0; i < 4; ++i) { sm0 += __builtin_amdgcn_exp2f(p0[i] - mx0); sm1 += __builtin_amdgcn_exp2f(p1[i] - mx1); }
            sm0 = wave_sum(sm0, lane); sm1 = wave_sum(sm1, lane);
            iv0 = 1.0f / sm0; iv1 = 1.0f / sm1;
        }
        ATT_GLOAD(0); ATT_LSTORE(0); __syncthreads();
#pragma unroll
        for (int c = 0; c < 8; ++c) {
            if (c < 7) ATT_GLOAD(c + 1);
            if (ui == 0) {
#pragma unroll
                for (int r = 0; r < 4; ++r) {
                    const int m = 32 * c + 4 * w + r;
                    const float d0 = wave_sum_dpp(dot4(sv[2 * r], q0)), d1 = wave_sum_dpp(dot4(sv[2 * r + 1], q1));
                    if (lane == 63) { sc[m] = d0; sc[256 + m] = d1; }
                }
                if (c < 7) FA_SLOAD(kp, c + 1); else FA_SLOAD(vp, 0);
            } else {
#pragma unroll
                for (int r = 0; r < 4; ++r) {
                    const int m = 32 * c + 4 * w + r;
                    const float p0 = __builtin_amdgcn_exp2f(sc[m] - mx0) * iv0, p1 = __builtin_amdgcn_exp2f(sc[256 + m] - mx1) * iv1;
                    a0 += sv[2 * r] * p0; a1 += sv[2 * r + 1] * p1;
                }
                if (c < 7) FA_SLOAD(vp, c + 1);
            }
            LAS unsigned char* slot = lds + (c & 1) * ATT_SLOT;
            if (c < 4) {
#pragma unroll
                for (int ml = 0; ml < 4; ++ml)
#pragma unroll
                    for (int ks = 0; ks < 8; ++ks) {
                        const bf16x8 Kf = *(LAS bf16x8*)(slot + (16 * ml + fr) * 528 + (32 * ks + 8 * fq) * 2);
                        S[4 * c + ml] = MFMA16(Kf, Qf[ks], ks == 0 ? zero4 : S[4 * c + ml]);
                    }
                if (c == 3) {
                    float mx = S[0][0];
#pragma unroll
                    for (int i = 0; i < 16; ++i) { mx = fmaxf(mx, fmaxf(fmaxf(S[i][0], S[i][1]), fmaxf(S[i][2], S[i][3]))); }
                    mx = fmaxf(mx, shx(mx, 16, lane)); mx = fmaxf(mx, shx(mx, 32, lane));
                    float sum = 0.f;
#pragma unroll
                    for (int i = 0; i < 16; ++i) {
#pragma unroll
                        for (int e = 0; e < 4; ++e) { S[i][e] = __builtin_amdgcn_exp2f(S[i][e] - mx); sum += S[i][e]; }
                    }
                    sum += shx(sum, 16, lane); sum += shx(sum, 32, lane);
                    inv = 1.0f / sum;
#pragma unroll
                    for (int a = 0; a < 8; ++a) {
                        u32x4 pw; pw.x = cvt_pk_bf16(S[2 * a][0], S[2 * a][1]); pw.y = cvt_pk_bf16(S[2 * a][2], S[2 * a][3]); pw.z = cvt_pk_bf16(S[2 * a + 1][0], S[2 * a + 1][1]); pw.w = cvt_pk_bf16(S[2 * a + 1][2], S[2 * a + 1][3]);
                        Pf[a] = __builtin_bit_cast(bf16x8, pw);
                    }
                }
            } else {
#pragma unroll
                for (int al = 0; al < 2; ++al)
#pragma unroll
                    for (int dt = 0; dt < 16; ++dt) {
                        LAS unsigned char* p = slot + (32 * al + 4 * fq + (fr >> 2)) * 528 + (16 * dt + 4 * (fr & 3)) * 2;
                        const bf16x8 Vf = tr_frag(p, p + 16 * 528);
                        Oa[dt] = MFMA16(Vf, Pf[2 * (c - 4) + al], (c == 4 && al == 0) ? zero4 : Oa[dt]);
                    }
            }
            if (c < 7) ATT_LSTORE((c + 1) & 1);
            __syncthreads();
        }
#pragma unroll
        for (int dt = 0; dt < 16; ++dt) *(u32x2*)(((bf16_t*)(F.ws + WS_O)) + rowq * D + h * 256 + 16 * dt + 4 * fq) = pack4(Oa[dt] * inv);
#undef ATT_GLOAD
#undef ATT_LSTORE
    }
#undef FA_SLOAD
    *(LAS f32x4*)(red + w * 512 + 4 * lane) = a0; *(LAS f32x4*)(red + w * 512 + 256 + 4 * lane) = a1;
    __syncthreads();
    {
        float o = 0.f;
#pragma unroll
        for (int ww = 0; ww < 8; ++ww) o += red[ww * 512 + tid];
        ((bf16_t*)(F.ws + WS_SO))[(size_t)sb * D + hp * 512 + tid] = (bf16_t)(cvt_pk_bf16(o, 0.f) & 0xffffu);
    }
    __syncthreads();
}
__device__ __forceinline__ void final_norm(Frame& F0) {
    Frame F = launder(F0);
    const int gw = F.bx * NWAVES + F.wave, NGW = F.G * NWAVES, lane = F.lane;
    f32x4 g[4];
#pragma unroll
    for (int jj = 0; jj < 4; ++jj) g[jj] = ((const f32x4*)FIN(24) + lane)[64 * jj];
    for (int m0 = 2 * gw; m0 < MP + MS; m0 += 2 * NGW) {
        f32x4 v[2][4];
#pragma unroll
        for (int r = 0; r < 2; ++r) {
            const int m = m0 + r;
            if (m < MP) {
                const u32x2* src = (const u32x2*)(((bf16_t*)(F.ws + WS_XB)) + (size_t)m * D) + lane;
#pragma unroll
                for (int jj = 0; jj < 4; ++jj) v[r][jj] = unpack4(src[64 * jj]);
            } else {
                const f32x4* src = (const f32x4*)(((float*)(F.ws + WS_XS)) + (size_t)(m - MP) * D) + lane;
#pragma unroll
                for (int jj = 0; jj < 4; ++jj) v[r][jj] = src[64 * jj];
            }
        }
#pragma unroll
        for (int r = 0; r < 2; ++r) {
            const int m = m0 + r; float s = 0.f;
#pragma unroll
            for (int jj = 0; jj < 4; ++jj) s += dot4(v[r][jj], v[r][jj]);
            float* dst = m < MP ? F.out + O_Y + (size_t)m * D : F.out + O_YS + (size_t)(m - MP) * D;
            const float rs = rsqrtf(wave_sum(s, lane) * (1.0f / D) + EPS);
#pragma unroll
            for (int jj = 0; jj < 4; ++jj) ((f32x4*)dst + lane)[64 * jj] = v[r][jj] * rs * g[jj];
        }
    }
}

struct Args { const float* in[25]; float* out; unsigned char* ws; int ph_lo, ph_hi; };
#define REP(bit) for (int rep_ = 0; rep_ < 1 + ((REP_MASK >> (bit)) & 1); ++rep_)
#ifndef XCD_VID
#define XCD_VID 0
#endif
#ifndef MK_SPLIT
#define MK_SPLIT 0
#endif
__global__ void __launch_bounds__(NWAVES * 64, 2) fwd(Args args) {
    extern __shared__ __attribute__((aligned(16))) unsigned char lds_raw[];
    Frame F0;
    F0.lds = (LAS unsigned char*)lds_raw;
    F0.tid = threadIdx.x; F0.lane = F0.tid & 63; F0.wave = __builtin_amdgcn_readfirstlane(F0.tid >> 6); F0.G = gridDim.x; F0.bx = blockIdx.x;
    F0.in = (in_tab_t)__builtin_amdgcn_kernarg_segment_ptr();     F0.out = args.out; F0.ws = args.ws;
    for (int u = F0.tid; u < (LDS_BYTES - LDSCTL_OFF) / 4; u += NWAVES * 64) ((LAS unsigned*)(F0.lds + LDSCTL_OFF))[u] = 0u;
    __syncthreads();
    XcdBarrier bar; bar.wave = F0.wave; bar.bar = (unsigned*)(args.ws + WS_CTL) + CW_BAR; bar.x = 0; bar.st = nullptr;
    if (!MK_SPLIT) bar = xcd_barrier_post((unsigned*)(args.ws + WS_CTL) + CW_BAR, (volatile LAS unsigned*)(F0.lds + MISC_OFF) + 8, F0.wave);
    unsigned* rankw = (unsigned*)(args.ws + WS_CTL) + CW_RANK;
    const unsigned my_xcc = xb_xcc_id();
    unsigned my_rank = 0u;
    if (F0.tid == 0) ((volatile LAS unsigned*)(F0.lds + MISC_OFF))[12] = __hip_atomic_fetch_add(rankw + 64 * my_xcc, 1u, __ATOMIC_RELAXED, __HIP_MEMORY_SCOPE_AGENT);
    __syncthreads();
    my_rank = __builtin_amdgcn_readfirstlane(((volatile LAS unsigned*)(F0.lds + MISC_OFF))[12]);
    F0.vid = F0.bx;
    int ph = 0;
    const int lo = args.ph_lo, hi = args.ph_hi;
#define PH_BEGIN if (ph >= lo && ph < hi) { Frame F = launder(F0);
#define PH_END } { const bool both_ = (ph >= lo && ph + 1 < hi); ++ph; if (!MK_SPLIT && both_) { XcdBarrier b2_ = bar; unsigned long long bp_ = uni64((unsigned long long)bar.bar); unsigned bx_ = __builtin_amdgcn_readfirstlane(bar.x); int bw_ = __builtin_amdgcn_readfirstlane(bar.wave); asm volatile("" : "+s"(bp_), "+s"(bx_), "+s"(bw_)); b2_.bar = (unsigned*)(GAS unsigned*)bp_; b2_.x = bx_; b2_.wave = bw_; xcd_barrier(b2_); } }

    PH_BEGIN REP(0) { p0_prologue(F0); __syncthreads(); } PH_END
    if (!MK_SPLIT && lo == 0) {
        unsigned nx = 0u, xi = 0u; bool even = (F0.G % 8) == 0;
        for (unsigned jx = 0; jx < 16; ++jx) { const unsigned c_ = __hip_atomic_load(rankw + 64 * jx, __ATOMIC_RELAXED, __HIP_MEMORY_SCOPE_AGENT); if (c_) { if (c_ != (unsigned)F0.G / 8u) even = false; if (jx < my_xcc) ++xi; ++nx; } }
        if (XCD_VID && even && nx == 8u) F0.vid = (int)(my_rank * 8u + xi);
        if (((REP_MASK >> 18) & 1) && !(even && nx == 8u && (unsigned)(F0.bx % 8) == xi) && F0.tid == 0) F0.out[O_YS + F0.bx] = __builtin_nanf("");
        F0.vid = __builtin_amdgcn_readfirstlane(F0.vid);
    }
    PH_BEGIN {
        if ((REP_MASK >> 17) & 1) {
            f32x4 pa[8]; bf16x8 pb = (bf16x8){(short)F.tid, 1, 2, 3, 4, 5, 6, 7};
#pragma unroll
            for (int i = 0; i < 8; ++i) pa[i] = (f32x4){(float)F.tid, 1.f, 2.f, (float)i};
#pragma unroll 1
            for (int it = 0; it < 512; ++it) {
#pragma unroll
                for (int r = 0; r < 4; ++r)
#pragma unroll
                    for (int i = 0; i < 8; ++i) pa[i] = MFMA16(pb, pb, pa[i]);
            }
            float sacc = 0.f;
#pragma unroll
            for (int i = 0; i < 8; ++i) sacc += pa[i][0] + pa[i][3];
            if (sacc == 12345.678f) ((float*)(F.ws + WS_Z))[F.tid] = sacc;
        }
        if ((REP_MASK >> 15) & 3) { pg8::Gemm gp{((bf16_t*)(F.ws + WS_XB)), ((bf16_t*)(F.ws + WS_C1)), MP, NC, ((REP_MASK >> 15) & 1) ? 1024 : 512}; pg8::StaticOrder Sp; Sp.init(MP, NC, F.G, (int)F.vid); EpiProbe Ep{((bf16_t*)(F.ws + WS_Z)), NC}; pg8::gemm_phase<EpiProbe, pg8::StaticOrder, true, true>(F.lds, gp, Sp, Ep, F.wave); }
        pg8::Gemm g{((bf16_t*)(F.ws + WS_MEMB)), ((bf16_t*)(F.ws + WS_WKV)), MMEM, 8192, D}; pg8::StaticOrder S; S.init(MMEM, 8192, F.G, (int)F.vid);
        EpiMemKV E{((float*)(F.ws + WS_SMALL + 65536)), F.out + O_MEMK, F.out + O_MEMV, ((bf16_t*)(F.ws + WS_KB)), ((bf16_t*)(F.ws + WS_VB))};
        REP(1) pg8::gemm_phase<EpiMemKV, pg8::StaticOrder, true, true>(F.lds, g, S, E, F.wave);
    } PH_END
#pragma unroll 1
    for (int l = 0; l < DEPTH; ++l) {
        const int j = l >> 1;
        if ((l & 1) == 0) {
            PH_BEGIN {
                pg8::Gemm g{((bf16_t*)(F.ws + WS_XB)), ((bf16_t*)(F.ws + WS_AB1)) + (size_t)j * NAB * D, MP, NAB, D}; pg8::StaticOrder S; S.init(MP, NAB, F.G, (int)F.vid);
                Unit u0{0, 0}; S.next(0, u0); rstd_table(((float*)(F.ws + WS_RSQ)), u0.pm, (LAS float*)(F.lds + RSTD_OFF), F.tid);
                EpiG1Even E{((float*)(F.ws + WS_RSQ)), ((bf16_t*)(F.ws + WS_Z)), ((float*)(F.ws + WS_VSQ)), F.out + O_POOLP + (size_t)j * 8 * 15 * 1024, (LAS const float*)(F.lds + RSTD_OFF), u0.pm};
                REP(2) pg8::gemm_phase<EpiG1Even, pg8::StaticOrder, true, true>(F.lds, g, S, E, F.wave);
                SEpiZ SE{((float*)(F.ws + WS_SMALL)), ((float*)(F.ws + WS_SZ)), 8192, 0};
                REP(3) skinny_gemm<SEpiZ>(F, ((bf16_t*)(F.ws + WS_XB)) + (size_t)MP * D, ((bf16_t*)(F.ws + WS_AB1)) + (size_t)j * NAB * D, NAB, D, SE);
            } PH_END
            PH_BEGIN {
                REP(4) for (int un = F.bx; un < 256; un += F.G) { if ((un & 1) == 0) sgu_chunk(F, j, un >> 1); else pool_chunk(F, j, un >> 1); }
                REP(5) for (int b = F.bx; b < MS; b += F.G) sample_mix_even(F, j, b);
            } PH_END
        } else {
            PH_BEGIN {
                pg8::Gemm g{((bf16_t*)(F.ws + WS_XB)), ((bf16_t*)(F.ws + WS_C1)) + (size_t)j * NC * D, MP, NC, D}; pg8::StaticOrder S; S.init(MP, NC, F.G, (int)F.vid);
                Unit u0{0, 0}; S.next(0, u0);
                for (int i = F.tid; i < 8 * 3 * 64; i += NWAVES * 64) { const int ui = i / 192, q = (i / 64) % 3, c = i & 63, pn = u0.pn + 4 * ui; ((LAS float*)(F.lds + CWL_OFF))[i] = pn < NC / 256 ? (FIN(18) + (size_t)j * 3 * 2048)[q * 2048 + pn * 64 + c] : 0.f; }
                rstd_table(((float*)(F.ws + WS_RSQ)), u0.pm, (LAS float*)(F.lds + RSTD_OFF), F.tid);
                EpiG1Odd E{((float*)(F.ws + WS_RSQ)), ((bf16_t*)(F.ws + WS_A2)), FIN(18) + (size_t)j * 3 * 2048, F.out + O_CONVP + (size_t)j * 8 * 2 * 2048, ((float*)(F.ws + WS_SIDE)), (LAS float*)(F.lds + HALO_OFF), (LAS const float*)(F.lds + RSTD_OFF), u0.pm, (LAS const float*)(F.lds + CWL_OFF), u0.pn};
                REP(6) pg8::gemm_phase<EpiG1Odd, pg8::StaticOrder, true, true>(F.lds, g, S, E, F.wave);
                SEpiZ SE{((float*)(F.ws + WS_SMALL)), ((float*)(F.ws + WS_SZ)), 8192, 1};
                REP(3) skinny_gemm<SEpiZ>(F, ((bf16_t*)(F.ws + WS_XB)) + (size_t)MP * D, ((bf16_t*)(F.ws + WS_C1)) + (size_t)j * NC * D, NC, D, SE);
            } PH_END
            PH_BEGIN {
                REP(5) for (int b = F.bx; b < MS; b += F.G) sample_conv_odd(F, j, b);
            } PH_END
        }
        PH_BEGIN {
            const bf16_t* W2 = ((l & 1) ? ((bf16_t*)(F.ws + WS_C2)) : ((bf16_t*)(F.ws + WS_AB2))) + (size_t)j * D * 2048;
            pg8::Gemm g{((bf16_t*)(F.ws + WS_A2)), W2, MP, D, 2048}; pg8::StaticOrder S; S.init(MP, D, F.G, (int)F.vid);
            if (l & 1) { Unit fu; for (int i = 0; S.next(i, fu); ++i) conv_fixup(((float*)(F.ws + WS_SIDE)), FIN(18) + (size_t)j * 3 * 2048, ((bf16_t*)(F.ws + WS_A2)), fu.pm, F.tid); asm volatile("s_waitcnt vmcnt(0)" ::: "memory"); __syncthreads(); }
            EpiRes E{((bf16_t*)(F.ws + WS_XB)), ((float*)(F.ws + WS_RSQ))};
            pg8::gemm_phase<EpiRes, pg8::StaticOrder, true, true>(F.lds, g, S, E, F.wave);
            SEpiRes SE{((float*)(F.ws + WS_XS)), ((bf16_t*)(F.ws + WS_XB)) + (size_t)MP * D, ((float*)(F.ws + WS_SMALL))};
            skinny_gemm<SEpiRes>(F, ((bf16_t*)(F.ws + WS_SA2)), W2, D, 2048, SE);
        } PH_END
        PH_BEGIN {
            pg8::Gemm g{((bf16_t*)(F.ws + WS_XB)), ((bf16_t*)(F.ws + WS_WQ)) + (size_t)l * D * D, MP, D, D}; pg8::StaticOrder S; S.init(MP, D, F.G, (int)F.vid);
            Unit u0{0, 0}; S.next(0, u0); rstd_table(((float*)(F.ws + WS_RSQ)), u0.pm, (LAS float*)(F.lds + RSTD_OFF), F.tid);
            EpiQ E{((float*)(F.ws + WS_RSQ)), ((bf16_t*)(F.ws + WS_Q)), (LAS const float*)(F.lds + RSTD_OFF), u0.pm};
            REP(8) pg8::gemm_phase<EpiQ, pg8::StaticOrder, true, true>(F.lds, g, S, E, F.wave);
            SEpiQ SE{((float*)(F.ws + WS_SMALL)), ((float*)(F.ws + WS_SQ))};
            REP(9) skinny_gemm<SEpiQ>(F, ((bf16_t*)(F.ws + WS_XB)) + (size_t)MP * D, ((bf16_t*)(F.ws + WS_WQ)) + (size_t)l * D * D, D, D, SE);
        } PH_END
        PH_BEGIN {
            if (F.G == 256) { REP(10) attn_fused(F, l); }
            else { attn_prompt(F, l); attn_sample(F, l); }
        } PH_END
        PH_BEGIN {
            pg8::Gemm g{((bf16_t*)(F.ws + WS_O)), ((bf16_t*)(F.ws + WS_WO)) + (size_t)l * D * D, MP, D, D}; pg8::StaticOrder S; S.init(MP, D, F.G, (int)F.vid);
            EpiRes E{((bf16_t*)(F.ws + WS_XB)), ((float*)(F.ws + WS_RSQ))};
            pg8::gemm_phase<EpiRes, pg8::StaticOrder, true, true>(F.lds, g, S, E, F.wave);
            SEpiRes SE{((float*)(F.ws + WS_XS)), ((bf16_t*)(F.ws + WS_XB)) + (size_t)MP * D, ((float*)(F.ws + WS_SMALL))};
            skinny_gemm<SEpiRes>(F, ((bf16_t*)(F.ws + WS_SO)), ((bf16_t*)(F.ws + WS_WO)) + (size_t)l * D * D, D, D, SE);
        } PH_END
    }
    PH_BEGIN final_norm(F0); PH_END
#undef PH_BEGIN
#undef PH_END
}
constexpr int N_PHASES = 2 + 6 * DEPTH + 1;

extern "C" void kernel_launch(void* const* d_in, const int* in_sizes, int n_in, void* d_out, int out_size, void* d_ws, size_t ws_size, hipStream_t stream) {
    static int grid = 0;
    if (grid == 0) {
        if (n_in != 25 || in_sizes[0] != MP * D || (size_t)out_size != O_END || ws_size < WS_END) { fprintf(stderr, "kernel_launch: unexpected shapes (n_in %d, in0 %d, out %d, ws %zu); nothing launched\n", n_in, n_in > 0 ? in_sizes[0] : -1, out_size, ws_size); grid = -1; return; }
        int dev = 0, cus = 0, per_cu = 0;
        if (hipGetDevice(&dev) != hipSuccess || hipDeviceGetAttribute(&cus, hipDeviceAttributeMultiprocessorCount, dev) != hipSuccess) { fprintf(stderr, "kernel_launch: device query failed\n"); grid = -1; return; }
        if (hipFuncSetAttribute((const void*)fwd, hipFuncAttributeMaxDynamicSharedMemorySize, LDS_BYTES) != hipSuccess) { fprintf(stderr, "kernel_launch: hipFuncSetAttribute failed\n"); grid = -1; return; }
        if (hipOccupancyMaxActiveBlocksPerMultiprocessor(&per_cu, (const void*)fwd, NWAVES * 64, LDS_BYTES) != hipSuccess || per_cu < 1) fprintf(stderr, "kernel_launch: note: occupancy query reports %d workgroups per CU\n", per_cu);
        (void)hipGetLastError();
        grid = cus;
    }
    if (grid < 0) return;
    if (hipMemsetAsync((char*)d_ws + WS_CTL, 0, CTL_ZERO_BYTES, stream) != hipSuccess) { fprintf(stderr, "kernel_launch: memset failed\n"); return; }
    Args a{};
    for (int i = 0; i < 25; ++i) a.in[i] = (const float*)d_in[i];
    a.out = (float*)d_out; a.ws = (unsigned char*)d_ws;
#if MK_SPLIT
    for (int p = 0; p < N_PHASES; ++p) { a.ph_lo = p; a.ph_hi = p + 1; hipLaunchKernelGGL(fwd, dim3(grid), dim3(NWAVES * 64), LDS_BYTES, stream, a); }
#else
    a.ph_lo = 0; a.ph_hi = N_PHASES;
    hipLaunchKernelGGL(fwd, dim3(grid), dim3(NWAVES * 64), LDS_BYTES, stream, a);
#endif
    const hipError_t le = hipPeekAtLastError();
    if (le != hipSuccess) fprintf(stderr, "kernel_launch: launch failed: %s\n", hipGetErrorName(le));
}
```

Before: 2.240 ms.

## Partition work per XCD and use XCD-local barriers between phases

Each workgroup is assigned to an XCD slice (xq = bx&7), and prompt-batch and sample-row work is partitioned so every XCD handles its own batch element and its own 16 sample rows. This lets most phase boundaries use a cheaper XCD-local barrier in place of the full cross-XCD barrier, with a global flag falling back to the full barrier when the grid layout is not the expected one. The skinny sample GEMM is rewritten as a 16-row-per-XCD variant with templated N and K-split. The prologue double-buffers its weight-transpose loads and row loads to overlap memory latency. The main risk is correctness of the local-only synchronisation if any phase reads data produced by another XCD.

Result: faster. 2.024 ms (-9.7%).

```diff
diff --git a/kernel.hip b/kernel.hip
--- a/kernel.hip
+++ b/kernel.hip
@@ -262,11 +262,28 @@
     __syncthreads();
 }
 
+__device__ __forceinline__ void xcd_barrier_local(const XcdBarrier& b) {
+    asm volatile("s_waitcnt vmcnt(0)" ::: "memory");
+    __syncthreads();
+    if (b.wave == 0 && hw_lane() == 0) {
+        unsigned* bar = b.bar;
+        __builtin_amdgcn_s_waitcnt(0);
+        const unsigned nloc = b.st[0] ? b.st[0] : 1u;
+        const unsigned old = xb_add(&bar[XB_XSUB(b.x)], 1u);
+        const unsigned gen = old / nloc;
+        if (old + 1u == (gen + 1u) * nloc) xb_add(&bar[XB_XGEN(b.x)], 1u);
+        else XB_SPIN(xb_ld(&bar[XB_XGEN(b.x)]) == gen, bar);
+        __builtin_amdgcn_fence(__ATOMIC_ACQUIRE, "agent");
+        asm volatile("s_waitcnt vmcnt(0)" ::: "memory");
+    }
+    __syncthreads();
+}
+
 typedef const float* fptr_t;
 typedef __attribute__((address_space(4))) const fptr_t* in_tab_t;
 struct Frame {
     LAS unsigned char* lds;
-    int tid, lane, wave, G, bx, vid;
+    int tid, lane, wave, G, bx, vid, xq, rk, rw;
     in_tab_t in;
     float* out;
     unsigned char* ws;
@@ -279,7 +296,7 @@
     int g_ = __builtin_amdgcn_readfirstlane(F0.G), b_ = __builtin_amdgcn_readfirstlane(F0.bx), v_ = __builtin_amdgcn_readfirstlane(F0.vid);
     unsigned long long w_ = uni64((unsigned long long)F0.ws), o_ = uni64((unsigned long long)F0.out), i_ = uni64((unsigned long long)F0.in);
     asm volatile("" : "+v"(ln_), "+s"(wv_), "+s"(g_), "+s"(b_), "+s"(v_), "+s"(w_), "+s"(o_), "+s"(i_));
-    F.tid = (wv_ << 6) | ln_; F.G = g_; F.bx = b_; F.vid = v_; F.ws = (unsigned char*)(GAS unsigned char*)w_; F.out = (float*)(GAS float*)o_; F.in = (in_tab_t)i_;
+    F.tid = (wv_ << 6) | ln_; F.G = g_; F.bx = b_; F.vid = v_; F.xq = b_ & 7; F.rk = b_ >> 3; F.rw = (g_ - (b_ & 7) + 7) >> 3; F.ws = (unsigned char*)(GAS unsigned char*)w_; F.out = (float*)(GAS float*)o_; F.in = (in_tab_t)i_;
     F.lane = ln_; F.wave = wv_;
     return F;
 }
@@ -512,35 +529,49 @@
     }
 };
 
-__device__ __forceinline__ void p0_tr_item(const float* W, int ldw, int k0, int srccol, const float* gk, float sc, bf16_t* WT, int K, int dstn0, LAS float* scr, int lane) {
-    float v[32];
+struct TrItem { const float* wp; int ldw; const float* gk; float sc; bf16_t* wt; int K; };
+__device__ __forceinline__ void p0_tr_desc(const float* W, int ldw, int K, int Nd, const float* gk, float sc, bf16_t* WT, int perm, int r, int lane, TrItem& t) {
+    const int nblk = Nd / 32, kb = r / nblk, nb = r % nblk, dstn0 = 32 * nb, dn = dstn0 + (lane & 31);
+    const int srccol = perm == 0 ? dn : (perm == 1 ? src_even(dn) : src_odd(dn));
+    t.wp = W + (size_t)(64 * kb + (lane >> 5)) * ldw + srccol; t.ldw = ldw; t.gk = gk ? gk + 64 * kb : nullptr; t.sc = sc; t.wt = WT + (size_t)dstn0 * K + 64 * kb; t.K = K;
+}
+__device__ __forceinline__ void p0_resolve(Frame& F, int it, int lane, TrItem& t) {
+    constexpr int I_AB1 = 16 * (NAB / 32), I_C1 = 16 * (NC / 32), I_2 = 32 * 32, I_SQ = 16 * 32, I_PM = 4 * 8;
+    int r = it;
+    if (r < 2 * I_AB1) { const int jj = r / I_AB1; p0_tr_desc(FIN(10) + (size_t)jj * D * NAB, NAB, D, NAB, FIN(7) + 2 * jj * D, 1.f, ((bf16_t*)(F.ws + WS_AB1)) + (size_t)jj * NAB * D, 1, r % I_AB1, lane, t); return; } r -= 2 * I_AB1;
+    if (r < 2 * I_C1) { const int jj = r / I_C1; p0_tr_desc(FIN(17) + (size_t)jj * D * NC, NC, D, NC, FIN(7) + (2 * jj + 1) * D, 1.f, ((bf16_t*)(F.ws + WS_C1)) + (size_t)jj * NC * D, 2, r % I_C1, lane, t); return; } r -= 2 * I_C1;
+    if (r < 2 * I_2) { const int jj = r / I_2; p0_tr_desc(FIN(16) + (size_t)jj * 2048 * D, D, 2048, D, nullptr, 1.f, ((bf16_t*)(F.ws + WS_AB2)) + (size_t)jj * D * 2048, 0, r % I_2, lane, t); return; } r -= 2 * I_2;
+    if (r < 2 * I_2) { const int jj = r / I_2; p0_tr_desc(FIN(19) + (size_t)jj * 2048 * D, D, 2048, D, nullptr, 1.f, ((bf16_t*)(F.ws + WS_C2)) + (size_t)jj * D * 2048, 0, r % I_2, lane, t); return; } r -= 2 * I_2;
+    if (r < 4 * I_SQ) { const int l = r / I_SQ; p0_tr_desc(FIN(20) + (size_t)l * D * D, D, D, D, FIN(8) + l * D, QSCALE, ((bf16_t*)(F.ws + WS_WQ)) + (size_t)l * D * D, 0, r % I_SQ, lane, t); return; } r -= 4 * I_SQ;
+    if (r < 4 * I_SQ) { const int l = r / I_SQ; p0_tr_desc(FIN(21) + (size_t)l * D * D, D, D, D, FIN(9) + l * D, 1.f, ((bf16_t*)(F.ws + WS_WKV)) + (size_t)(2 * l) * D * D, 0, r % I_SQ, lane, t); return; } r -= 4 * I_SQ;
+    if (r < 4 * I_SQ) { const int l = r / I_SQ; p0_tr_desc(FIN(22) + (size_t)l * D * D, D, D, D, FIN(9) + l * D, 1.f, ((bf16_t*)(F.ws + WS_WKV)) + (size_t)(2 * l + 1) * D * D, 0, r % I_SQ, lane, t); return; } r -= 4 * I_SQ;
+    if (r < 4 * I_SQ) { const int l = r / I_SQ; p0_tr_desc(FIN(23) + (size_t)l * D * D, D, D, D, nullptr, 1.f, ((bf16_t*)(F.ws + WS_WO)) + (size_t)l * D * D, 0, r % I_SQ, lane, t); return; } r -= 4 * I_SQ;
+    { const int jg = r / I_PM; p0_tr_desc(FIN(11) + (size_t)jg * 65536, 256, 256, 256, nullptr, 1.f, ((bf16_t*)(F.ws + WS_PMT)) + (size_t)jg * 65536, 0, r % I_PM, lane, t); }
+}
+__device__ __forceinline__ void p0_tr_load(const TrItem& t, int lane, float (&v)[32], f32x4& g0, f32x4& g1) {
     const int c = lane & 7;
-    f32x4 g0 = (f32x4){sc, sc, sc, sc}, g1 = g0;
-    if (gk) { g0 = *(const f32x4*)(gk + k0 + 8 * c) * sc; g1 = *(const f32x4*)(gk + k0 + 8 * c + 4) * sc; }
-    const float* wp = W + (size_t)(k0 + (lane >> 5)) * ldw + srccol;
-#pragma unroll
-    for (int i = 0; i < 32; ++i) v[i] = wp[(size_t)(2 * i) * ldw];
+    g0 = (f32x4){t.sc, t.sc, t.sc, t.sc}; g1 = g0;
+    if (t.gk) { g0 = *(const f32x4*)(t.gk + 8 * c) * t.sc; g1 = *(const f32x4*)(t.gk + 8 * c + 4) * t.sc; }
+#pragma unroll
+    for (int i = 0; i < 32; ++i) v[i] = t.wp[(size_t)(2 * i) * t.ldw];
+}
+__device__ __forceinline__ void p0_tr_finish(const TrItem& t, int lane, const float (&v)[32], f32x4 g0, f32x4 g1, LAS float* scr) {
 #pragma unroll
     for (int i = 0; i < 32; ++i) scr[(2 * i + (lane >> 5)) * 33 + (lane & 31)] = v[i];
     LDS_WAIT(); asm volatile("" ::: "memory");
+    const int c = lane & 7;
 #pragma unroll
     for (int jj = 0; jj < 4; ++jj) {
         const int n = (lane >> 3) + 8 * jj; const LAS float* s = scr + (8 * c) * 33 + n;
         u32x4 o; o.x = cvt_pk_bf16(s[0 * 33] * g0[0], s[1 * 33] * g0[1]); o.y = cvt_pk_bf16(s[2 * 33] * g0[2], s[3 * 33] * g0[3]); o.z = cvt_pk_bf16(s[4 * 33] * g1[0], s[5 * 33] * g1[1]); o.w = cvt_pk_bf16(s[6 * 33] * g1[2], s[7 * 33] * g1[3]);
-        *(u32x4*)(WT + (size_t)(dstn0 + n) * K + k0 + 8 * c) = o;
+        *(u32x4*)(t.wt + (size_t)n * t.K + 8 * c) = o;
     }
     LDS_WAIT(); asm volatile("" ::: "memory");
 }
-__device__ __forceinline__ void p0_tr_matrix(const float* W, int ldw, int K, int Nd, const float* gk, float sc, bf16_t* WT, int perm, int r, LAS float* scr, int lane) {
-    const int nblk = Nd / 32, kb = r / nblk, nb = r % nblk, dstn0 = 32 * nb, dn = dstn0 + (lane & 31);
-    const int srccol = perm == 0 ? dn : (perm == 1 ? src_even(dn) : src_odd(dn));
-    p0_tr_item(W, ldw, 64 * kb, srccol, gk, sc, WT, K, dstn0, scr, lane);
-}
-__device__ __forceinline__ float p0_row(const float* src, bf16_t* dst, float* copy, int lane) {
-    const f32x4* xr = (const f32x4*)src + lane;
-    f32x4 v[4]; float s = 0.f;
-#pragma unroll
-    for (int jj = 0; jj < 4; ++jj) { v[jj] = xr[64 * jj]; s += dot4(v[jj], v[jj]); }
+__device__ __forceinline__ float p0_row_finish(const f32x4 (&v)[4], bf16_t* dst, float* copy, int lane) {
+    float s = 0.f;
+#pragma unroll
+    for (int jj = 0; jj < 4; ++jj) s += dot4(v[jj], v[jj]);
     s = wave_sum(s, lane);
     u32x2* o8 = (u32x2*)dst + lane;
 #pragma unroll
@@ -557,30 +588,41 @@
     const int gw = F.bx * NWAVES + F.wave, NGW = F.G * NWAVES, lane = F.lane;
     constexpr int I_AB1 = 16 * (NAB / 32), I_C1 = 16 * (NC / 32), I_2 = 32 * 32, I_SQ = 16 * 32, I_PM = 4 * 8;
     constexpr int NITEMS = 2 * I_AB1 + 2 * I_C1 + 4 * I_2 + 16 * I_SQ + 8 * I_PM;
-    for (int it = gw; it < NITEMS; it += NGW) {
-        int r = it;
-        if (r < 2 * I_AB1) { const int jj = r / I_AB1; p0_tr_matrix(FIN(10) + (size_t)jj * D * NAB, NAB, D, NAB, FIN(7) + 2 * jj * D, 1.f, ((bf16_t*)(F.ws + WS_AB1)) + (size_t)jj * NAB * D, 1, r % I_AB1, scr, lane); continue; } r -= 2 * I_AB1;
-        if (r < 2 * I_C1) { const int jj = r / I_C1; p0_tr_matrix(FIN(17) + (size_t)jj * D * NC, NC, D, NC, FIN(7) + (2 * jj + 1) * D, 1.f, ((bf16_t*)(F.ws + WS_C1)) + (size_t)jj * NC * D, 2, r % I_C1, scr, lane); continue; } r -= 2 * I_C1;
-        if (r < 2 * I_2) { const int jj = r / I_2; p0_tr_matrix(FIN(16) + (size_t)jj * 2048 * D, D, 2048, D, nullptr, 1.f, ((bf16_t*)(F.ws + WS_AB2)) + (size_t)jj * D * 2048, 0, r % I_2, scr, lane); continue; } r -= 2 * I_2;
-        if (r < 2 * I_2) { const int jj = r / I_2; p0_tr_matrix(FIN(19) + (size_t)jj * 2048 * D, D, 2048, D, nullptr, 1.f, ((bf16_t*)(F.ws + WS_C2)) + (size_t)jj * D * 2048, 0, r % I_2, scr, lane); continue; } r -= 2 * I_2;
-        if (r < 4 * I_SQ) { const int l = r / I_SQ; p0_tr_matrix(FIN(20) + (size_t)l * D * D, D, D, D, FIN(8) + l * D, QSCALE, ((bf16_t*)(F.ws + WS_WQ)) + (size_t)l * D * D, 0, r % I_SQ, scr, lane); continue; } r -= 4 * I_SQ;
-        if (r < 4 * I_SQ) { const int l = r / I_SQ; p0_tr_matrix(FIN(21) + (size_t)l * D * D, D, D, D, FIN(9) + l * D, 1.f, ((bf16_t*)(F.ws + WS_WKV)) + (size_t)(2 * l) * D * D, 0, r % I_SQ, scr, lane); continue; } r -= 4 * I_SQ;
-        if (r < 4 * I_SQ) { const int l = r / I_SQ; p0_tr_matrix(FIN(22) + (size_t)l * D * D, D, D, D, FIN(9) + l * D, 1.f, ((bf16_t*)(F.ws + WS_WKV)) + (size_t)(2 * l + 1) * D * D, 0, r % I_SQ, scr, lane); continue; } r -= 4 * I_SQ;
-        if (r < 4 * I_SQ) { const int l = r / I_SQ; p0_tr_matrix(FIN(23) + (size_t)l * D * D, D, D, D, nullptr, 1.f, ((bf16_t*)(F.ws + WS_WO)) + (size_t)l * D * D, 0, r % I_SQ, scr, lane); continue; } r -= 4 * I_SQ;
-        { const int jg = r / I_PM; p0_tr_matrix(FIN(11) + (size_t)jg * 65536, 256, 256, 256, nullptr, 1.f, ((bf16_t*)(F.ws + WS_PMT)) + (size_t)jg * 65536, 0, r % I_PM, scr, lane); }
-    }
-    for (int m = gw; m < MP + MS + MMEM; m += NGW) {
-        if (m < MP) {
-            const float s = p0_row(FIN(0) + (size_t)m * D, ((bf16_t*)(F.ws + WS_XB)) + (size_t)m * D, nullptr, lane);
-            if (lane < 16) ((float*)(F.ws + WS_RSQ))[(size_t)m * 16 + lane] = lane == 0 ? s : 0.f;
-        } else if (m < MP + MS) {
-            const int b = m - MP;
-            const float s = p0_row(FIN(1) + (size_t)b * D, ((bf16_t*)(F.ws + WS_XB)) + (size_t)m * D, ((float*)(F.ws + WS_XS)) + (size_t)b * D, lane);
-            if (lane < 32) ((float*)(F.ws + WS_SMALL))[b * 32 + lane] = lane == 0 ? s : 0.f;
-        } else {
-            const int t = m - MP - MS;
-            const float s = p0_row(FIN(2) + (size_t)t * D, ((bf16_t*)(F.ws + WS_MEMB)) + (size_t)t * D, nullptr, lane);
-            if (lane == 0) ((float*)(F.ws + WS_SMALL + 65536))[t] = rsqrtf(s * (1.0f / D) + EPS);
+    if (gw < NITEMS) {
+        TrItem cur, nxt; float va[32], vb[32]; f32x4 ga0, ga1, gb0, gb1;
+        p0_resolve(F, gw, lane, cur); p0_tr_load(cur, lane, va, ga0, ga1);
+        for (int it = gw; it < NITEMS; it += 2 * NGW) {
+            const bool h1 = it + NGW < NITEMS, h2 = it + 2 * NGW < NITEMS;
+            if (h1) { p0_resolve(F, it + NGW, lane, nxt); p0_tr_load(nxt, lane, vb, gb0, gb1); }
+            p0_tr_finish(cur, lane, va, ga0, ga1, scr);
+            if (h2) { p0_resolve(F, it + 2 * NGW, lane, cur); p0_tr_load(cur, lane, va, ga0, ga1); }
+            if (h1) p0_tr_finish(nxt, lane, vb, gb0, gb1, scr);
+        }
+    }
+    for (int m0 = 2 * gw; m0 < MP + MS + MMEM; m0 += 2 * NGW) {
+        f32x4 v[2][4];
+#pragma unroll
+        for (int r = 0; r < 2; ++r) {
+            const int m = m0 + r;
+            const float* src = m < MP ? FIN(0) + (size_t)m * D : (m < MP + MS ? FIN(1) + (size_t)(m - MP) * D : FIN(2) + (size_t)(m - MP - MS) * D);
+#pragma unroll
+            for (int jj = 0; jj < 4; ++jj) v[r][jj] = ((const f32x4*)src + lane)[64 * jj];
+        }
+#pragma unroll
+        for (int r = 0; r < 2; ++r) {
+            const int m = m0 + r;
+            if (m < MP) {
+                const float s = p0_row_finish(v[r], ((bf16_t*)(F.ws + WS_XB)) + (size_t)m * D, nullptr, lane);
+                if (lane < 16) ((float*)(F.ws + WS_RSQ))[(size_t)m * 16 + lane] = lane == 0 ? s : 0.f;
+            } else if (m < MP + MS) {
+                const int b = m - MP;
+                const float s = p0_row_finish(v[r], ((bf16_t*)(F.ws + WS_XB)) + (size_t)m * D, ((float*)(F.ws + WS_XS)) + (size_t)b * D, lane);
+                if (lane < 32) ((float*)(F.ws + WS_SMALL))[b * 32 + lane] = lane == 0 ? s : 0.f;
+            } else {
+                const int t = m - MP - MS;
+                const float s = p0_row_finish(v[r], ((bf16_t*)(F.ws + WS_MEMB)) + (size_t)t * D, nullptr, lane);
+                if (lane == 0) ((float*)(F.ws + WS_SMALL + 65536))[t] = rsqrtf(s * (1.0f / D) + EPS);
+            }
         }
     }
 }
@@ -740,8 +782,8 @@
     LAS unsigned char* lds = F.lds;
     const int tid = F.tid, lane = F.lane, w = F.wave, fr = lane & 15, fq = lane >> 4;
     const bf16_t* Kl = ((bf16_t*)(F.ws + WS_KB)) + (size_t)layer * MMEM * D; const bf16_t* Vl = ((bf16_t*)(F.ws + WS_VB)) + (size_t)layer * MMEM * D;
-    for (int unit = F.bx; unit < 512; unit += F.G) {
-        const int bh = unit >> 4, b = bh >> 2, h = bh & 3, qb = unit & 15;
+    for (int kk = F.rk; kk < 64; kk += F.rw) {
+        const int b = F.xq, h = kk >> 4, qb = kk & 15;
         const size_t rowq = (size_t)b * SEQ + qb * 128 + 16 * w + fr;
         bf16x8 Qf[8];
 #pragma unroll
@@ -805,54 +847,64 @@
     }
 }
 
-template <class Epi>
-__device__ __forceinline__ void skinny_gemm(Frame& F0, const bf16_t* A, const bf16_t* Bt, int N, int K, const Epi& E) {
+template <class Epi, int N>
+__device__ __forceinline__ void sgemm16(Frame& F0, const bf16_t* A, const bf16_t* Bt, int K, const Epi& E) {
     Frame F = launder(F0);
     LAS unsigned char* lds = F.lds;
+    constexpr int CW = N / 32, NT = CW / 16, KS = NT == 2 ? 8 : (NT == 10 ? 4 : 2), NG = 8 / KS, NTW = NT / NG;
+    static_assert(NT * 16 == CW && NTW * NG == NT && 2 * CW <= NWAVES * 64, "sgemm16 geometry");
     const int tid = F.tid, lane = F.lane, w = F.wave, fr = lane & 15, fq = lane >> 4;
-    const int nstrips = N / 32, kslice = K / 8, nks = kslice / 32;
-    for (int strip = F.bx; strip < nstrips; strip += F.G) {
-        f32x4 acc[8][2];
-#pragma unroll
-        for (int mt = 0; mt < 8; ++mt) { acc[mt][0] = (f32x4){0.f, 0.f, 0.f, 0.f}; acc[mt][1] = (f32x4){0.f, 0.f, 0.f, 0.f}; }
-        const bf16_t* ap = A + (size_t)fr * K + w * kslice + 8 * fq; const bf16_t* bp = Bt + (size_t)(strip * 32 + fr) * K + w * kslice + 8 * fq;
-        for (int kb = 0; kb < nks; kb += 4) {
-            bf16x8 Bf[4][2], Af[4][8];
+    const int ksi = w % KS, ng = w / KS, kslice = K / KS, nkb = kslice / 128;
+    const bf16_t* A16 = A + (size_t)(16 * F.xq) * K;
+    for (int slot = F.rk; slot < 32; slot += F.rw) {
+        const int erow = tid / (CW / 8), ecg = tid % (CW / 8); const bool eact = tid < 2 * CW;
+        typename Epi::Pre pre{};
+        if (eact) pre = E.pre(16 * F.xq + erow, slot * CW + 8 * ecg);
+        f32x4 acc[NTW];
+#pragma unroll
+        for (int jn = 0; jn < NTW; ++jn) acc[jn] = (f32x4){0.f, 0.f, 0.f, 0.f};
+        const bf16_t* ap = A16 + (size_t)fr * K + ksi * kslice + 8 * fq;
+        const bf16_t* bp = Bt + (size_t)(slot * CW + (ng * NTW) * 16 + fr) * K + ksi * kslice + 8 * fq;
+        for (int kb = 0; kb < nkb; ++kb) {
+            bf16x8 Af[4], Bf[4][NTW];
 #pragma unroll
             for (int k4 = 0; k4 < 4; ++k4) {
-                Bf[k4][0] = *(const bf16x8*)(bp + 32 * (kb + k4)); Bf[k4][1] = *(const bf16x8*)(bp + (size_t)16 * K + 32 * (kb + k4));
-#pragma unroll
-                for (int mt = 0; mt < 8; ++mt) Af[k4][mt] = *(const bf16x8*)(ap + (size_t)(16 * mt) * K + 32 * (kb + k4));
+                Af[k4] = *(const bf16x8*)(ap + 128 * kb + 32 * k4);
+#pragma unroll
+                for (int jn = 0; jn < NTW; ++jn) Bf[k4][jn] = *(const bf16x8*)(bp + (size_t)(16 * jn) * K + 128 * kb + 32 * k4);
             }
 #pragma unroll
             for (int k4 = 0; k4 < 4; ++k4)
 #pragma unroll
-                for (int mt = 0; mt < 8; ++mt) { acc[mt][0] = MFMA16(Bf[k4][0], Af[k4][mt], acc[mt][0]); acc[mt][1] = MFMA16(Bf[k4][1], Af[k4][mt], acc[mt][1]); }
-        }
-#pragma unroll
-        for (int mt = 0; mt < 8; ++mt)
-#pragma unroll
-            for (int nt = 0; nt < 2; ++nt) *(LAS f32x4*)(lds + ((size_t)((w * 128 + 16 * mt + fr) * 32 + 16 * nt + 4 * fq)) * 4) = acc[mt][nt];
+                for (int jn = 0; jn < NTW; ++jn) acc[jn] = MFMA16(Bf[k4][jn], Af[k4], acc[jn]);
+        }
+#pragma unroll
+        for (int jn = 0; jn < NTW; ++jn) *(LAS f32x4*)(lds + ((size_t)((ksi * 16 + fr) * CW + (ng * NTW + jn) * 16 + 4 * fq)) * 4) = acc[jn];
         __syncthreads();
-        const int row = tid >> 2, cq = tid & 3;
-        f32x4 s0 = (f32x4){0.f, 0.f, 0.f, 0.f}, s1 = s0;
-#pragma unroll
-        for (int ww = 0; ww < 8; ++ww) { const LAS f32x4* p = (const LAS f32x4*)(lds + ((size_t)((ww * 128 + row) * 32 + 8 * cq)) * 4); s0 += p[0]; s1 += p[1]; }
-        E(row, strip, strip * 32 + 8 * cq, s0, s1);
+        if (eact) {
+            f32x4 s0 = (f32x4){0.f, 0.f, 0.f, 0.f}, s1 = s0;
+#pragma unroll
+            for (int kk = 0; kk < KS; ++kk) { const LAS f32x4* p = (const LAS f32x4*)(lds + ((size_t)((kk * 16 + erow) * CW + 8 * ecg)) * 4); s0 += p[0]; s1 += p[1]; }
+            E(16 * F.xq + erow, slot, slot * CW + 8 * ecg, s0, s1, pre);
+        }
         __syncthreads();
     }
 }
 struct SEpiZ {
+    struct Pre { float rs; };
     const float* rsqs; float* SZ; int ldz, mode;
-    __device__ __forceinline__ void operator()(int row, int strip, int col, f32x4 s0, f32x4 s1) const {
-        const float rs = rstd32(rsqs + row * 32); const int oc0 = mode == 0 ? src_even(col) : src_odd(col), oc1 = mode == 0 ? src_even(col + 4) : src_odd(col + 4);
-        float* p = SZ + (size_t)row * ldz; *(f32x4*)(p + oc0) = s0 * rs; *(f32x4*)(p + oc1) = s1 * rs;
+    __device__ __forceinline__ Pre pre(int row, int col) const { return Pre{rstd32(rsqs + row * 32)}; }
+    __device__ __forceinline__ void operator()(int row, int strip, int col, f32x4 s0, f32x4 s1, const Pre& p) const {
+        const int oc0 = mode == 0 ? src_even(col) : src_odd(col), oc1 = mode == 0 ? src_even(col + 4) : src_odd(col + 4);
+        float* q = SZ + (size_t)row * ldz; *(f32x4*)(q + oc0) = s0 * p.rs; *(f32x4*)(q + oc1) = s1 * p.rs;
     }
 };
 struct SEpiRes {
+    struct Pre { f32x4 x0, x1; };
     float* xs; bf16_t* xb; float* rsqs;
-    __device__ __forceinline__ void operator()(int row, int strip, int col, f32x4 s0, f32x4 s1) const {
-        float* p = xs + (size_t)row * D + col; const f32x4 o0 = *(const f32x4*)p + s0, o1 = *(const f32x4*)(p + 4) + s1;
+    __device__ __forceinline__ Pre pre(int row, int col) const { const float* q = xs + (size_t)row * D + col; return Pre{*(const f32x4*)q, *(const f32x4*)(q + 4)}; }
+    __device__ __forceinline__ void operator()(int row, int strip, int col, f32x4 s0, f32x4 s1, const Pre& pr) const {
+        float* p = xs + (size_t)row * D + col; const f32x4 o0 = pr.x0 + s0, o1 = pr.x1 + s1;
         *(f32x4*)p = o0; *(f32x4*)(p + 4) = o1; *(u32x4*)(xb + (size_t)row * D + col) = pack8(o0, o1);
         const int ln = ((row & 15) << 2) | ((col >> 3) & 3);
         float ss = dot4(o0, o0) + dot4(o1, o1); ss += shx(ss, 1, ln); ss += shx(ss, 2, ln);
@@ -860,9 +912,11 @@
     }
 };
 struct SEpiQ {
+    struct Pre { float rs; };
     const float* rsqs; float* SQ;
-    __device__ __forceinline__ void operator()(int row, int strip, int col, f32x4 s0, f32x4 s1) const {
-        const float rs = rstd32(rsqs + row * 32); float* p = SQ + (size_t)row * D + col; *(f32x4*)p = s0 * rs; *(f32x4*)(p + 4) = s1 * rs;
+    __device__ __forceinline__ Pre pre(int row, int col) const { return Pre{rstd32(rsqs + row * 32)}; }
+    __device__ __forceinline__ void operator()(int row, int strip, int col, f32x4 s0, f32x4 s1, const Pre& p) const {
+        float* q = SQ + (size_t)row * D + col; *(f32x4*)q = s0 * p.rs; *(f32x4*)(q + 4) = s1 * p.rs;
     }
 };
 __device__ __forceinline__ void sample_mix_even(Frame& F0, int j, int b) {
@@ -931,8 +985,8 @@
     LAS float* sc = (LAS float*)F.lds;
     LAS float* red = sc + 512;
     const int tid = F.tid, lane = F.lane, w = F.wave;
-    for (int item = F.bx; item < 256; item += F.G) {
-        const int b = item >> 1, hp = item & 1;
+    for (int item = F.rk; item < 32; item += F.rw) {
+        const int b = 16 * F.xq + (item >> 1), hp = item & 1;
         const float* qp = ((float*)(F.ws + WS_SQ)) + (size_t)b * D + hp * 512;
         const f32x4 q0 = *(const f32x4*)(qp + 4 * lane), q1 = *(const f32x4*)(qp + 256 + 4 * lane);
         const float* kp = FIN(5) + ((size_t)(layer * 128 + b) * 256) * 1024 + hp * 512 + 4 * lane;
@@ -996,7 +1050,7 @@
     const int tid = F.tid, lane = F.lane, w = F.wave, fr = lane & 15, fq = lane >> 4;
     const bf16_t* Kl = ((bf16_t*)(F.ws + WS_KB)) + (size_t)layer * MMEM * D; const bf16_t* Vl = ((bf16_t*)(F.ws + WS_VB)) + (size_t)layer * MMEM * D;
     LAS float* sc = (LAS float*)(lds + FA_SC); LAS float* red = (LAS float*)(lds + FA_RED);
-    const int sb = F.bx >> 1, hp = F.bx & 1;
+    const int sb = 16 * F.xq + (F.rk >> 1), hp = F.rk & 1;
     const float* qp = ((float*)(F.ws + WS_SQ)) + (size_t)sb * D + hp * 512;
     const f32x4 q0 = *(const f32x4*)(qp + 4 * lane), q1 = *(const f32x4*)(qp + 256 + 4 * lane);
     const float* kp = FIN(5) + ((size_t)(layer * 128 + sb) * 256 + 4 * w) * 1024 + hp * 512;
@@ -1008,8 +1062,8 @@
     FA_SLOAD(kp, 0);
 #pragma unroll 1
     for (int ui = 0; ui < 2; ++ui) {
-        const int unit = F.bx + 256 * ui;
-        const int bh = unit >> 4, b = bh >> 2, h = bh & 3, qb = unit & 15;
+        const int kk = 2 * F.rk + ui;
+        const int b = F.xq, h = kk >> 4, qb = kk & 15;
         const size_t rowq = (size_t)b * SEQ + qb * 128 + 16 * w + fr;
         bf16x8 Qf[8];
 #pragma unroll
@@ -1114,11 +1168,12 @@
 }
 __device__ __forceinline__ void final_norm(Frame& F0) {
     Frame F = launder(F0);
-    const int gw = F.bx * NWAVES + F.wave, NGW = F.G * NWAVES, lane = F.lane;
+    const int gwx = F.rk * NWAVES + F.wave, NGX = F.rw * NWAVES, lane = F.lane;
     f32x4 g[4];
 #pragma unroll
     for (int jj = 0; jj < 4; ++jj) g[jj] = ((const f32x4*)FIN(24) + lane)[64 * jj];
-    for (int m0 = 2 * gw; m0 < MP + MS; m0 += 2 * NGW) {
+    for (int p = gwx; p < SEQ / 2 + 8; p += NGX) {
+        const int m0 = p < SEQ / 2 ? F.xq * SEQ + 2 * p : MP + 16 * F.xq + 2 * (p - SEQ / 2);
         f32x4 v[2][4];
 #pragma unroll
         for (int r = 0; r < 2; ++r) {
@@ -1148,6 +1203,9 @@
 
 struct Args { const float* in[25]; float* out; unsigned char* ws; int ph_lo, ph_hi; };
 #define REP(bit) for (int rep_ = 0; rep_ < 1 + ((REP_MASK >> (bit)) & 1); ++rep_)
+#ifndef XCD_LOCAL
+#define XCD_LOCAL 1
+#endif
 #ifndef XCD_VID
 #define XCD_VID 0
 #endif
@@ -1172,15 +1230,17 @@
     my_rank = __builtin_amdgcn_readfirstlane(((volatile LAS unsigned*)(F0.lds + MISC_OFF))[12]);
     F0.vid = F0.bx;
     int ph = 0;
+    bool local_ok = false;
     const int lo = args.ph_lo, hi = args.ph_hi;
 #define PH_BEGIN if (ph >= lo && ph < hi) { Frame F = launder(F0);
-#define PH_END } { const bool both_ = (ph >= lo && ph + 1 < hi); ++ph; if (!MK_SPLIT && both_) { XcdBarrier b2_ = bar; unsigned long long bp_ = uni64((unsigned long long)bar.bar); unsigned bx_ = __builtin_amdgcn_readfirstlane(bar.x); int bw_ = __builtin_amdgcn_readfirstlane(bar.wave); asm volatile("" : "+s"(bp_), "+s"(bx_), "+s"(bw_)); b2_.bar = (unsigned*)(GAS unsigned*)bp_; b2_.x = bx_; b2_.wave = bw_; xcd_barrier(b2_); } }
+#define PH_END } { const bool both_ = (ph >= lo && ph + 1 < hi); ++ph; if (!MK_SPLIT && both_) { XcdBarrier b2_ = bar; unsigned long long bp_ = uni64((unsigned long long)bar.bar); unsigned bx_ = __builtin_amdgcn_readfirstlane(bar.x); int bw_ = __builtin_amdgcn_readfirstlane(bar.wave); asm volatile("" : "+s"(bp_), "+s"(bx_), "+s"(bw_)); b2_.bar = (unsigned*)(GAS unsigned*)bp_; b2_.x = bx_; b2_.wave = bw_; if (local_ok && ph > 2) xcd_barrier_local(b2_); else xcd_barrier(b2_); if ((REP_MASK >> 19) & 1) xcd_barrier(b2_); if (ph == 2) local_ok = XCD_LOCAL && lo == 0 && __builtin_amdgcn_readfirstlane(__hip_atomic_load(rankw + 64 * 20, __ATOMIC_RELAXED, __HIP_MEMORY_SCOPE_AGENT)) == 0u;     } }
 
     PH_BEGIN REP(0) { p0_prologue(F0); __syncthreads(); } PH_END
     if (!MK_SPLIT && lo == 0) {
         unsigned nx = 0u, xi = 0u; bool even = (F0.G % 8) == 0;
         for (unsigned jx = 0; jx < 16; ++jx) { const unsigned c_ = __hip_atomic_load(rankw + 64 * jx, __ATOMIC_RELAXED, __HIP_MEMORY_SCOPE_AGENT); if (c_) { if (c_ != (unsigned)F0.G / 8u) even = false; if (jx < my_xcc) ++xi; ++nx; } }
         if (XCD_VID && even && nx == 8u) F0.vid = (int)(my_rank * 8u + xi);
+        if (!(even && nx == 8u && (unsigned)(F0.bx % 8) == xi) && F0.tid == 0) __hip_atomic_store(rankw + 64 * 20, 1u, __ATOMIC_RELAXED, __HIP_MEMORY_SCOPE_AGENT);
         if (((REP_MASK >> 18) & 1) && !(even && nx == 8u && (unsigned)(F0.bx % 8) == xi) && F0.tid == 0) F0.out[O_YS + F0.bx] = __builtin_nanf("");
         F0.vid = __builtin_amdgcn_readfirstlane(F0.vid);
     }
@@ -1214,13 +1274,15 @@
                 pg8::Gemm g{((bf16_t*)(F.ws + WS_XB)), ((bf16_t*)(F.ws + WS_AB1)) + (size_t)j * NAB * D, MP, NAB, D}; pg8::StaticOrder S; S.init(MP, NAB, F.G, (int)F.vid);
                 Unit u0{0, 0}; S.next(0, u0); rstd_table(((float*)(F.ws + WS_RSQ)), u0.pm, (LAS float*)(F.lds + RSTD_OFF), F.tid);
                 EpiG1Even E{((float*)(F.ws + WS_RSQ)), ((bf16_t*)(F.ws + WS_Z)), ((float*)(F.ws + WS_VSQ)), F.out + O_POOLP + (size_t)j * 8 * 15 * 1024, (LAS const float*)(F.lds + RSTD_OFF), u0.pm};
+                SEpiZ SE{((float*)(F.ws + WS_SMALL)), ((float*)(F.ws + WS_SZ)), 8192, 0};
+                const bool s_first = (F.rk & 1) != 0;
+                if (s_first) { REP(3) sgemm16<SEpiZ, NAB>(F, ((bf16_t*)(F.ws + WS_XB)) + (size_t)MP * D, ((bf16_t*)(F.ws + WS_AB1)) + (size_t)j * NAB * D, D, SE); }
                 REP(2) pg8::gemm_phase<EpiG1Even, pg8::StaticOrder, true, true>(F.lds, g, S, E, F.wave);
-                SEpiZ SE{((float*)(F.ws + WS_SMALL)), ((float*)(F.ws + WS_SZ)), 8192, 0};
-                REP(3) skinny_gemm<SEpiZ>(F, ((bf16_t*)(F.ws + WS_XB)) + (size_t)MP * D, ((bf16_t*)(F.ws + WS_AB1)) + (size_t)j * NAB * D, NAB, D, SE);
+                if (!s_first) { REP(3) sgemm16<SEpiZ, NAB>(F, ((bf16_t*)(F.ws + WS_XB)) + (size_t)MP * D, ((bf16_t*)(F.ws + WS_AB1)) + (size_t)j * NAB * D, D, SE); }
             } PH_END
             PH_BEGIN {
-                REP(4) for (int un = F.bx; un < 256; un += F.G) { if ((un & 1) == 0) sgu_chunk(F, j, un >> 1); else pool_chunk(F, j, un >> 1); }
-                REP(5) for (int b = F.bx; b < MS; b += F.G) sample_mix_even(F, j, b);
+                REP(4) for (int i = F.rk; i < 32; i += F.rw) { if ((i & 1) == 0) sgu_chunk(F, j, 16 * F.xq + (i >> 1)); else pool_chunk(F, j, 16 * F.xq + (i >> 1)); }
+                REP(5) for (int i = F.rk; i < 16; i += F.rw) sample_mix_even(F, j, 16 * F.xq + i);
             } PH_END
         } else {
             PH_BEGIN {
@@ -1229,12 +1291,14 @@
                 for (int i = F.tid; i < 8 * 3 * 64; i += NWAVES * 64) { const int ui = i / 192, q = (i / 64) % 3, c = i & 63, pn = u0.pn + 4 * ui; ((LAS float*)(F.lds + CWL_OFF))[i] = pn < NC / 256 ? (FIN(18) + (size_t)j * 3 * 2048)[q * 2048 + pn * 64 + c] : 0.f; }
                 rstd_table(((float*)(F.ws + WS_RSQ)), u0.pm, (LAS float*)(F.lds + RSTD_OFF), F.tid);
                 EpiG1Odd E{((float*)(F.ws + WS_RSQ)), ((bf16_t*)(F.ws + WS_A2)), FIN(18) + (size_t)j * 3 * 2048, F.out + O_CONVP + (size_t)j * 8 * 2 * 2048, ((float*)(F.ws + WS_SIDE)), (LAS float*)(F.lds + HALO_OFF), (LAS const float*)(F.lds + RSTD_OFF), u0.pm, (LAS const float*)(F.lds + CWL_OFF), u0.pn};
+                SEpiZ SE{((float*)(F.ws + WS_SMALL)), ((float*)(F.ws + WS_SZ)), 8192, 1};
+                const bool s_first = (F.rk & 1) != 0;
+                if (s_first) { REP(3) sgemm16<SEpiZ, NC>(F, ((bf16_t*)(F.ws + WS_XB)) + (size_t)MP * D, ((bf16_t*)(F.ws + WS_C1)) + (size_t)j * NC * D, D, SE); }
                 REP(6) pg8::gemm_phase<EpiG1Odd, pg8::StaticOrder, true, true>(F.lds, g, S, E, F.wave);
-                SEpiZ SE{((float*)(F.ws + WS_SMALL)), ((float*)(F.ws + WS_SZ)), 8192, 1};
-                REP(3) skinny_gemm<SEpiZ>(F, ((bf16_t*)(F.ws + WS_XB)) + (size_t)MP * D, ((bf16_t*)(F.ws + WS_C1)) + (size_t)j * NC * D, NC, D, SE);
+                if (!s_first) { REP(3) sgemm16<SEpiZ, NC>(F, ((bf16_t*)(F.ws + WS_XB)) + (size_t)MP * D, ((bf16_t*)(F.ws + WS_C1)) + (size_t)j * NC * D, D, SE); }
             } PH_END
             PH_BEGIN {
-                REP(5) for (int b = F.bx; b < MS; b += F.G) sample_conv_odd(F, j, b);
+                REP(5) for (int i = F.rk; i < 16; i += F.rw) sample_conv_odd(F, j, 16 * F.xq + i);
             } PH_END
         }
         PH_BEGIN {
@@ -1244,7 +1308,7 @@
             EpiRes E{((bf16_t*)(F.ws + WS_XB)), ((float*)(F.ws + WS_RSQ))};
             pg8::gemm_phase<EpiRes, pg8::StaticOrder, true, true>(F.lds, g, S, E, F.wave);
             SEpiRes SE{((float*)(F.ws + WS_XS)), ((bf16_t*)(F.ws + WS_XB)) + (size_t)MP * D, ((float*)(F.ws + WS_SMALL))};
-            skinny_gemm<SEpiRes>(F, ((bf16_t*)(F.ws + WS_SA2)), W2, D, 2048, SE);
+            sgemm16<SEpiRes, D>(F, ((bf16_t*)(F.ws + WS_SA2)), W2, 2048, SE);
         } PH_END
         PH_BEGIN {
             pg8::Gemm g{((bf16_t*)(F.ws + WS_XB)), ((bf16_t*)(F.ws + WS_WQ)) + (size_t)l * D * D, MP, D, D}; pg8::StaticOrder S; S.init(MP, D, F.G, (int)F.vid);
@@ -1252,7 +1316,7 @@
             EpiQ E{((float*)(F.ws + WS_RSQ)), ((bf16_t*)(F.ws + WS_Q)), (LAS const float*)(F.lds + RSTD_OFF), u0.pm};
             REP(8) pg8::gemm_phase<EpiQ, pg8::StaticOrder, true, true>(F.lds, g, S, E, F.wave);
             SEpiQ SE{((float*)(F.ws + WS_SMALL)), ((float*)(F.ws + WS_SQ))};
-            REP(9) skinny_gemm<SEpiQ>(F, ((bf16_t*)(F.ws + WS_XB)) + (size_t)MP * D, ((bf16_t*)(F.ws + WS_WQ)) + (size_t)l * D * D, D, D, SE);
+            REP(9) sgemm16<SEpiQ, D>(F, ((bf16_t*)(F.ws + WS_XB)) + (size_t)MP * D, ((bf16_t*)(F.ws + WS_WQ)) + (size_t)l * D * D, D, SE);
         } PH_END
         PH_BEGIN {
             if (F.G == 256) { REP(10) attn_fused(F, l); }
@@ -1263,7 +1327,7 @@
             EpiRes E{((bf16_t*)(F.ws + WS_XB)), ((float*)(F.ws + WS_RSQ))};
             pg8::gemm_phase<EpiRes, pg8::StaticOrder, true, true>(F.lds, g, S, E, F.wave);
             SEpiRes SE{((float*)(F.ws + WS_XS)), ((bf16_t*)(F.ws + WS_XB)) + (size_t)MP * D, ((float*)(F.ws + WS_SMALL))};
-            skinny_gemm<SEpiRes>(F, ((bf16_t*)(F.ws + WS_SO)), ((bf16_t*)(F.ws + WS_WO)) + (size_t)l * D * D, D, D, SE);
+            sgemm16<SEpiRes, D>(F, ((bf16_t*)(F.ws + WS_SO)), ((bf16_t*)(F.ws + WS_WO)) + (size_t)l * D * D, D, SE);
         } PH_END
     }
     PH_BEGIN final_norm(F0); PH_END
```
